# Kernel optimization log

Measured on AMD Instinct MI355X. Metric: run time of the kernel, lower is better.

The kernel has to match this reference:

```python
"""One inference step of a hybrid diffusion / flow-matching trunk (DEPTH layers) for two groups of requests sharing the same weights.

Layer pattern: even layers = RWKV-7 time mixing (head group A) and gated DeltaNet (head group B) as parallel head groups (one combined input projection, one output projection); odd layers = multi-scale pooling mixer. Every layer then has a SwiGLU FFN. Each sub-layer: RMSNorm -> adaLN (shift, scale) -> mixer -> gated residual. One final RMSNorm.

Inputs:
  x_prompt    (BATCH, SEQ, D_MODEL)           context tokens of new requests (modulated by c_ctx)
  x_sample    (DEC_BATCH, DEC_SEQ, D_MODEL)   noisy latent tokens, grid width GRID_W
  state_rwkv  (DEC_BATCH, N_AB, 2, H_A, HEAD_A, HEAD_A)   final context RWKV-7 states [fwd, bwd], (value, key) layout
  state_delta (DEC_BATCH, N_AB, 2, H_B, HEAD_B, HEAD_B)   final context gated-DeltaNet states [fwd, bwd], (key, value) layout
  c (DEC_BATCH, D_MODEL) conditioning, c_ctx (D_MODEL,) learned context modulation vector, then weights.
Outputs (tuple):
  y_prompt        (BATCH, SEQ, D_MODEL)
  y_sample        (DEC_BATCH, DEC_SEQ, D_MODEL)
  new_state_rwkv  (BATCH, N_AB, 2, H_A, HEAD_A, HEAD_A)
  new_state_delta (BATCH, N_AB, 2, H_B, HEAD_B, HEAD_B)
"""
import jax, jax.numpy as jnp
from jax import lax
import numpy as np

D_MODEL = 2048
BATCH = 16
SEQ = 256
DEPTH = 4
DEC_BATCH = 8
DEC_SEQ = 1024

GRID_W = 64
N_AB = (DEPTH + 1) // 2
N_POOL = DEPTH // 2
C_A = D_MODEL // 2
HEAD_A = 64
H_A = C_A // HEAD_A
DECAY_LORA = 64
ICLR_LORA = 64
GATE_LORA = 160
C_B = D_MODEL // 2
HEAD_B = 128
H_B = C_B // HEAD_B
CONV_W = 3
CHUNK = 64
C_PA = 3 * C_A + 2 * DECAY_LORA + 2 * ICLR_LORA + GATE_LORA
C_PB = 4 * C_B + 4 * H_B
C_IN = C_PA + C_PB
POOL_WINDOWS = (2, 4, 8, 16)
N_POOL_GROUPS = 4
C_G = D_MODEL // N_POOL_GROUPS
D_FF = ((8 * D_MODEL + 3 * 256 - 1) // (3 * 256)) * 256
RMS_EPS = 1e-6
GN_EPS = 64e-5


def _rmsnorm(x, w):
    xf = x.astype(jnp.float32)
    y = xf * lax.rsqrt(jnp.mean(xf * xf, -1, keepdims=True) + RMS_EPS)
    return (y * w.astype(jnp.float32)).astype(x.dtype)


def _l2norm(x, eps):
    return x * lax.rsqrt(jnp.sum(x * x, -1, keepdims=True) + eps)


def _from_prev(x, axis):
    pad = [(0, 0)] * x.ndim
    pad[axis] = (1, 0)
    return lax.slice_in_dim(jnp.pad(x, pad), 0, x.shape[axis], axis=axis)


def _from_next(x, axis):
    pad = [(0, 0)] * x.ndim
    pad[axis] = (0, 1)
    return lax.slice_in_dim(jnp.pad(x, pad), 1, x.shape[axis] + 1, axis=axis)


def _token_shift(p, grid):
    b, t, ch = p.shape
    if grid:
        rows = t // GRID_W
        p4 = p.reshape(b, rows, GRID_W, ch // 4, 4)
        s = jnp.stack([_from_prev(p4[..., 0], 2), _from_next(p4[..., 1], 2),
                       _from_prev(p4[..., 2], 1), _from_next(p4[..., 3], 1)], -1)
    else:
        p2 = p.reshape(b, t, ch // 2, 2)
        s = jnp.stack([_from_prev(p2[..., 0], 1), _from_next(p2[..., 1], 1)], -1)
    return s.reshape(b, t, ch)


def _centred_dwconv(x, w):
    t = x.shape[1]
    half = CONV_W // 2
    xp = jnp.pad(x, ((0, 0), (half, CONV_W - 1 - half), (0, 0)))
    return sum(xp[:, j:j + t] * w[j] for j in range(CONV_W))


def _groupnorm_heads(y, w, b):
    mu = jnp.mean(y, -1, keepdims=True)
    var = jnp.mean(jnp.square(y - mu), -1, keepdims=True)
    return (y - mu) * lax.rsqrt(var + GN_EPS) * w + b


def _rwkv7_scan(r, w, k, v, a, bb, s0, reverse):
    def step(S, inp):
        r_t, w_t, k_t, v_t, a_t, b_t = inp
        sa = jnp.einsum('bhvk,bhk->bhv', S, a_t)
        S = S * w_t[:, :, None, :] + sa[..., None] * b_t[:, :, None, :] + v_t[..., None] * k_t[:, :, None, :]
        return S, jnp.einsum('bhvk,bhk->bhv', S, r_t)
    xs = tuple(jnp.moveaxis(z, 1, 0) for z in (r, w, k, v, a, bb))
    S, ys = lax.scan(step, s0, xs, reverse=reverse)
    return jnp.moveaxis(ys, 0, 1), S


def _gdn_chunked(q, k, v, g, beta, s0):
    bn, t, h, dk = q.shape
    dv = v.shape[-1]
    n = t // CHUNK

    def blk(z):
        return jnp.moveaxis(z.reshape(bn, n, CHUNK, *z.shape[2:]), 3, 2)
    q = blk(q) * (dk ** -0.5)
    k = blk(k)
    v = blk(v)
    beta = blk(beta)
    g = jnp.cumsum(blk(g), axis=-1)
    idx = jnp.arange(CHUNK)
    incl = idx[:, None] >= idx[None, :]
    strict = idx[:, None] > idx[None, :]
    decay = jnp.exp(jnp.where(incl, g[..., :, None] - g[..., None, :], -jnp.inf))
    kb = k * beta[..., None]
    lmat = jnp.einsum('bnhik,bnhjk->bnhij', kb, k) * decay * strict
    amat = lmat + jnp.eye(CHUNK, dtype=lmat.dtype)
    rhs = jnp.concatenate([v * beta[..., None], kb * jnp.exp(g)[..., None]], -1)
    sol = lax.linalg.triangular_solve(amat, rhs, left_side=True, lower=True, unit_diagonal=True)
    u, wy = sol[..., :dv], sol[..., dv:]
    attn = jnp.einsum('bnhik,bnhjk->bnhij', q, k) * decay
    qg = q * jnp.exp(g)[..., None]
    g_last = g[..., -1]
    k_dec = k * jnp.exp(g_last[..., None] - g)[..., None]

    def step(S, inp):
        qg_c, w_c, u_c, attn_c, kd_c, gl_c = inp
        v_new = u_c - jnp.einsum('bhck,bhkv->bhcv', w_c, S)
        o = jnp.einsum('bhck,bhkv->bhcv', qg_c, S) + jnp.einsum('bhij,bhjv->bhiv', attn_c, v_new)
        S = S * jnp.exp(gl_c)[..., None, None] + jnp.einsum('bhck,bhcv->bhkv', kd_c, v_new)
        return S, o
    xs = tuple(jnp.moveaxis(z, 1, 0) for z in (qg, wy, u, attn, k_dec, g_last))
    S, o = lax.scan(step, s0, xs)
    o = jnp.transpose(o, (1, 0, 3, 2, 4)).reshape(bn, t, h, dv)
    return o, S


def _mixer_ab(h, grid, s_rwkv0, s_delta0, w_in, w_out, mu, w0, w2, a0, a2, g2, k_k, k_a, r_k,
              ln_w, ln_b, conv_w, a_log, dt_bias, gn_w):
    f32 = jnp.float32
    b, t, _ = h.shape
    p = h @ w_in
    pa = p[..., :C_PA]
    pa = (pa + (_token_shift(pa, grid) - pa) * mu).astype(f32)
    r, k, v, w_lo, a_lo, g_lo = jnp.split(
        pa, [C_A, 2 * C_A, 3 * C_A, 3 * C_A + 2 * DECAY_LORA, 3 * C_A + 2 * DECAY_LORA + 2 * ICLR_LORA], -1)
    w_lo = jnp.tanh(w_lo.reshape(b, t, 2, DECAY_LORA))
    a_lo = a_lo.reshape(b, t, 2, ICLR_LORA)
    w_log = -jax.nn.softplus(-(w0 + jnp.einsum('btdr,drc->btdc', w_lo, w2))) - 0.5
    decay = jnp.exp(-jnp.exp(w_log))
    iclr = jax.nn.sigmoid(a0 + jnp.einsum('btdr,drc->btdc', a_lo, a2))
    gate = jax.nn.sigmoid(g_lo) @ g2

    def heads(z):
        return z.reshape(b, t, H_A, HEAD_A)
    kk = _l2norm(heads(k * k_k), 1e-12)
    rh, vh = heads(r), heads(v)
    lnw, lnb = ln_w.reshape(H_A, HEAD_A), ln_b.reshape(H_A, HEAD_A)
    ys, fin_a = [], []
    for d in range(2):
        k_d = heads(k * (1 + (iclr[:, :, d] - 1) * k_a))
        y_d, s_d = _rwkv7_scan(rh, heads(decay[:, :, d]), k_d, vh, -kk, kk * heads(iclr[:, :, d]),
                               s_rwkv0[:, d].astype(f32), d == 1)
        ys.append(_groupnorm_heads(y_d, lnw, lnb) + jnp.sum(rh * k_d * r_k, -1, keepdims=True) * vh)
        fin_a.append(s_d)
    o_a = (ys[0] + ys[1]).reshape(b, t, C_A) * gate
    pb = p[..., C_PA:]
    qkv = jax.nn.silu(_centred_dwconv(pb[..., :3 * C_B], conv_w)).astype(f32)
    qd, kd, vd = jnp.split(qkv, 3, -1)
    qd = _l2norm(qd.reshape(b, t, H_B, HEAD_B), 1e-6)
    kd = _l2norm(kd.reshape(b, t, H_B, HEAD_B), 1e-6)
    vd = vd.reshape(b, t, H_B, HEAD_B)
    z = pb[..., 3 * C_B:4 * C_B].astype(f32).reshape(b, t, H_B, HEAD_B)
    beta = jax.nn.sigmoid(pb[..., 4 * C_B:4 * C_B + 2 * H_B].astype(f32)).reshape(b, t, 2, H_B)
    alpha = pb[..., 4 * C_B + 2 * H_B:].astype(f32).reshape(b, t, 2, H_B)
    g_log = -jnp.exp(a_log) * jax.nn.softplus(alpha + dt_bias)
    o_f, s_f = _gdn_chunked(qd, kd, vd, g_log[:, :, 0], beta[:, :, 0], s_delta0[:, 0].astype(f32))
    fl = lambda u_: jnp.flip(u_, 1)
    o_r, s_r = _gdn_chunked(fl(qd), fl(kd), fl(vd), fl(g_log[:, :, 1]), fl(beta[:, :, 1]),
                            s_delta0[:, 1].astype(f32))
    o_bd = o_f + fl(o_r)
    o_bd = o_bd * lax.rsqrt(jnp.mean(o_bd * o_bd, -1, keepdims=True) + RMS_EPS) * gn_w * jax.nn.silu(z)
    o_b = o_bd.reshape(b, t, C_B)
    out = jnp.concatenate([o_a, o_b], -1).astype(h.dtype) @ w_out
    return out, jnp.stack(fin_a, 1).astype(h.dtype), jnp.stack([s_f, s_r], 1).astype(h.dtype)


def _multiscale_pool(h, w_pool, scale):
    f32 = jnp.float32
    b, t, _ = h.shape
    hf = h.astype(f32)
    cs = jnp.pad(jnp.cumsum(hf, 1), ((0, 0), (1, 0), (0, 0)))
    pos = jnp.arange(t)
    means = []
    for gi, win in enumerate(POOL_WINDOWS):
        lo = jnp.clip(pos - win // 2, 0, t)
        hi = jnp.clip(pos - win // 2 + win, 0, t)
        cg = cs[..., gi * C_G:(gi + 1) * C_G]
        s = jnp.take(cg, hi, axis=1) - jnp.take(cg, lo, axis=1)
        means.append(s / (hi - lo).astype(f32)[:, None])
    p = jnp.stack(means, 2) - hf.reshape(b, t, N_POOL_GROUPS, C_G)
    y = jnp.einsum('btgc,gce->btge', p, w_pool).reshape(b, t, D_MODEL)
    return (y * scale).astype(h.dtype)


def _swiglu(h, wg, wu, wd):
    return (jax.nn.silu(h @ wg) * (h @ wu)) @ wd


def _trunk(x, cond, grid, s_rwkv0, s_delta0, shared, ab, pool, keep_state):
    mod_w, mod_b, norm_mix_w, norm_ffn_w, norm_final_w, w_gate, w_up, w_down = shared
    pool_w, pool_scale = pool
    cond_act = jax.nn.silu(cond)
    st_r, st_d = [], []
    for l in range(DEPTH):
        mod = (cond_act @ mod_w[l] + mod_b[l]).reshape(cond.shape[0], 1, 6, D_MODEL)
        shift_m, scale_m, gate_m, shift_f, scale_f, gate_f = (mod[:, :, j] for j in range(6))
        h = _rmsnorm(x, norm_mix_w[l]) * (1 + scale_m) + shift_m
        i = l // 2
        if l % 2 == 0:
            out, s_r, s_d = _mixer_ab(h, grid, s_rwkv0[:, i], s_delta0[:, i], *(prm[i] for prm in ab))
            if keep_state:
                st_r.append(s_r)
                st_d.append(s_d)
        else:
            out = _multiscale_pool(h, pool_w[i], pool_scale[i])
        x = x + gate_m * out
        h = _rmsnorm(x, norm_ffn_w[l]) * (1 + scale_f) + shift_f
        x = x + gate_f * _swiglu(h, w_gate[l], w_up[l], w_down[l])
    y = _rmsnorm(x, norm_final_w)
    if keep_state:
        return y, jnp.stack(st_r, 1), jnp.stack(st_d, 1)
    return y, None, None


def setup_inputs(seed: int = 0) -> dict:
    key = jax.random.key(seed)
    ks = iter(jax.random.split(key, 48))
    f32 = jnp.float32
    D = D_MODEL

    def nrm(shape, s):
        return jax.random.normal(next(ks), shape, f32) * s

    def uni(shape, lo, hi):
        return jax.random.uniform(next(ks), shape, f32, minval=lo, maxval=hi)

    dt = jnp.exp(uni((N_AB, 2, H_B), float(np.log(1e-3)), float(np.log(1e-1))))
    return {
        'x_prompt': nrm((BATCH, SEQ, D), 1.0),
        'x_sample': nrm((DEC_BATCH, DEC_SEQ, D), 1.0),
        'state_rwkv': nrm((DEC_BATCH, N_AB, 2, H_A, HEAD_A, HEAD_A), 1.0),
        'state_delta': nrm((DEC_BATCH, N_AB, 2, H_B, HEAD_B, HEAD_B), 0.3),
        'c': nrm((DEC_BATCH, D), 1.0),
        'c_ctx': nrm((D,), 1.0),
        'mod_w': nrm((DEPTH, D, 6 * D), 0.5 * D ** -0.5),
        'mod_b': nrm((DEPTH, 6 * D), 0.02),
        'norm_mix_w': 1.0 + nrm((DEPTH, D), 0.05),
        'norm_ffn_w': 1.0 + nrm((DEPTH, D), 0.05),
        'norm_final_w': 1.0 + nrm((D,), 0.05),
        'ab_w_in': nrm((N_AB, D, C_IN), D ** -0.5),
        'ab_w_out': nrm((N_AB, C_A + C_B, D), (C_A + C_B) ** -0.5),
        'rwkv_mu': uni((N_AB, C_PA), 0.0, 1.0),
        'rwkv_w0': uni((N_AB, 2, C_A), -6.0, -1.0),
        'rwkv_w2': nrm((N_AB, 2, DECAY_LORA, C_A), 0.1 * DECAY_LORA ** -0.5),
        'rwkv_a0': nrm((N_AB, 2, C_A), 0.1),
        'rwkv_a2': nrm((N_AB, 2, ICLR_LORA, C_A), 0.5 * ICLR_LORA ** -0.5),
        'rwkv_g2': nrm((N_AB, GATE_LORA, C_A), GATE_LORA ** -0.5),
        'rwkv_k_k': 0.85 + nrm((N_AB, C_A), 0.05),
        'rwkv_k_a': 1.0 + nrm((N_AB, C_A), 0.05),
        'rwkv_r_k': nrm((N_AB, H_A, HEAD_A), 0.1),
        'rwkv_ln_w': 1.0 + nrm((N_AB, C_A), 0.05),
        'rwkv_ln_b': nrm((N_AB, C_A), 0.01),
        'gdn_conv_w': nrm((N_AB, CONV_W, 3 * C_B), CONV_W ** -0.5),
        'gdn_a_log': jnp.log(uni((N_AB, 2, H_B), 1.0, 16.0)),
        'gdn_dt_bias': dt + jnp.log(-jnp.expm1(-dt)),
        'gdn_norm_w': 1.0 + nrm((N_AB, HEAD_B), 0.05),
        'pool_w': nrm((N_POOL, N_POOL_GROUPS, C_G, C_G), C_G ** -0.5),
        'pool_scale': 1.0 + nrm((N_POOL, D), 0.1),
        'ffn_w_gate': nrm((DEPTH, D, D_FF), D ** -0.5),
        'ffn_w_up': nrm((DEPTH, D, D_FF), D ** -0.5),
        'ffn_w_down': nrm((DEPTH, D_FF, D), D_FF ** -0.5),
    }


def reference(x_prompt, x_sample, state_rwkv, state_delta, c, c_ctx, mod_w, mod_b, norm_mix_w,
              norm_ffn_w, norm_final_w, ab_w_in, ab_w_out, rwkv_mu, rwkv_w0, rwkv_w2, rwkv_a0, rwkv_a2,
              rwkv_g2, rwkv_k_k, rwkv_k_a, rwkv_r_k, rwkv_ln_w, rwkv_ln_b, gdn_conv_w, gdn_a_log,
              gdn_dt_bias, gdn_norm_w, pool_w, pool_scale, ffn_w_gate, ffn_w_up, ffn_w_down):
    shared = (mod_w, mod_b, norm_mix_w, norm_ffn_w, norm_final_w, ffn_w_gate, ffn_w_up, ffn_w_down)
    ab = (ab_w_in, ab_w_out, rwkv_mu, rwkv_w0, rwkv_w2, rwkv_a0, rwkv_a2, rwkv_g2, rwkv_k_k, rwkv_k_a,
          rwkv_r_k, rwkv_ln_w, rwkv_ln_b, gdn_conv_w, gdn_a_log, gdn_dt_bias, gdn_norm_w)
    pool = (pool_w, pool_scale)
    bp = x_prompt.shape[0]
    zero_r = jnp.zeros((bp, N_AB, 2, H_A, HEAD_A, HEAD_A), x_prompt.dtype)
    zero_d = jnp.zeros((bp, N_AB, 2, H_B, HEAD_B, HEAD_B), x_prompt.dtype)
    y_prompt, new_state_rwkv, new_state_delta = _trunk(x_prompt, c_ctx[None, :], False, zero_r, zero_d,
                                                       shared, ab, pool, True)
    y_sample, _, _ = _trunk(x_sample, c, True, state_rwkv, state_delta, shared, ab, pool, False)
    return (y_prompt, y_sample, new_state_rwkv, new_state_delta)
```

## Files before the change

kernel.hip:

```cpp
#include <hip/hip_runtime.h>
#include <cstdio>
#include <cstdint>

namespace pg8 {
#define PG8_LAS __attribute__((address_space(3)))
typedef unsigned short bf16_t;
typedef short bf16x8 __attribute__((ext_vector_type(8)));
typedef float f32x4 __attribute__((ext_vector_type(4)));
typedef unsigned u32x4 __attribute__((ext_vector_type(4)));
constexpr int BM = 256, BK = 64, HALF = 128, HTB = HALF * BK * 2  , STAGE_BYTES = 8 * HTB, NXCD = 8, WGM = 8;

__host__ __device__ __forceinline__ int lds_byte(int r, int c) { const int st = (r >> 4) * 2 + (c >> 5), rr = r & 15, cc = c & 31, ob = rr * 64 + cc * 2; return st * 1024 + (ob ^ (((ob >> 9) & 1) << 5)); }
__host__ __device__ __forceinline__ void stage_rc(int b, int& R, int& C) { const int st = b / 1024, sb = b % 1024, swz = sb ^ (((sb >> 9) & 1) << 5); R = (st >> 1) * 16 + swz / 64; C = (st & 1) * 32 + (swz % 64) / 2; }
__host__ __device__ __forceinline__ int perm32(int rho) { const int n = rho >> 4, i = rho & 15; return 8 * (i >> 2) + 4 * n + (i & 3); }

struct Unit { int pm, pn; };
struct Gemm { const bf16_t* A; const bf16_t* Bt; int M, N, K, lda, ldb, gsh, gk; };

struct StaticOrder {
    int nM, nN, nwg, G, c;
    __host__ __device__ void init(int M, int N, int G_, int c_) { nM = M / BM; nN = N / BM; nwg = nM * nN; G = G_; c = c_; }
    __host__ __device__ bool next(int i, Unit& u) const {
        const long L = (long)i * G + c; if (L >= nwg) return false;
        int wgid = (int)L; { const int q = nwg / NXCD, r = nwg % NXCD, xcd = wgid % NXCD, off = wgid / NXCD; wgid = (xcd < r ? xcd * (q + 1) : r * (q + 1) + (xcd - r) * q) + off; }
        const int nig = WGM * nN, gid = wgid / nig, fm = gid * WGM, gsz = (nM - fm) < WGM ? (nM - fm) : WGM;
        u.pm = fm + ((wgid % nig) % gsz); u.pn = (wgid % nig) / gsz; return true;
    }
    __device__ __forceinline__ void a_ready(const Unit&) const {}
    __device__ __forceinline__ void done(const Unit&) const {}
};

__device__ __forceinline__ unsigned cvt_pk_bf16(float lo, float hi) { unsigned r; asm volatile("v_cvt_pk_bf16_f32 %0, %1, %2" : "=v"(r) : "v"(lo), "v"(hi)); return r; }

__device__ __forceinline__ int cond_of_panel(int pm) { return pm < 16 ? 0 : 1 + ((pm - 16) >> 2); }

struct EpiBf16 {
    static constexpr bool PERM = true, AFTER_DRAIN = false;
    bf16_t* O; int ldc;
    __device__ __forceinline__ void operator()(const f32x4 (&acc)[2][2][4][2], const Unit& u, int wr, int wc, int fr, int fq) const {
        const int row0 = u.pm * BM + wr * 64 + fr; const int col0 = u.pn * BM + wc * 32 + 8 * fq;
#pragma unroll
        for (int ai = 0; ai < 2; ++ai)
#pragma unroll
            for (int m = 0; m < 4; ++m) { bf16_t* rowp = O + (size_t)(row0 + ai * HALF + m * 16) * ldc + col0;
#pragma unroll
                for (int bj = 0; bj < 2; ++bj) { const f32x4 v0 = acc[ai][bj][m][0], v1 = acc[ai][bj][m][1];
                    u32x4 w; w.x = cvt_pk_bf16(v0[0], v0[1]); w.y = cvt_pk_bf16(v0[2], v0[3]); w.z = cvt_pk_bf16(v1[0], v1[1]); w.w = cvt_pk_bf16(v1[2], v1[3]);
                    *(u32x4*)(rowp + bj * HALF) = w; } }
    }
};
struct EpiSwiGLU {
    static constexpr bool PERM = true, AFTER_DRAIN = false;
    bf16_t* O; int ldc;
    __device__ __forceinline__ void operator()(const f32x4 (&acc)[2][2][4][2], const Unit& u, int wr, int wc, int fr, int fq) const {
        const int row0 = u.pm * BM + wr * 64 + fr; const int col0 = u.pn * HALF + wc * 32 + 8 * fq;
#pragma unroll
        for (int ai = 0; ai < 2; ++ai)
#pragma unroll
            for (int m = 0; m < 4; ++m) { bf16_t* rowp = O + (size_t)(row0 + ai * HALF + m * 16) * ldc + col0;
                float o[8];
#pragma unroll
                for (int n = 0; n < 2; ++n)
#pragma unroll
                    for (int e = 0; e < 4; ++e) { const float gte = acc[ai][0][m][n][e], up = acc[ai][1][m][n][e]; o[n * 4 + e] = gte * __builtin_amdgcn_rcpf(1.0f + __expf(-gte)) * up; }
                u32x4 w; w.x = cvt_pk_bf16(o[0], o[1]); w.y = cvt_pk_bf16(o[2], o[3]); w.z = cvt_pk_bf16(o[4], o[5]); w.w = cvt_pk_bf16(o[6], o[7]);
                *(u32x4*)rowp = w; }
    }
};
struct EpiResid {
    static constexpr bool PERM = false, AFTER_DRAIN = false;
    const float* xin_p; const float* xin_s; float* xout; const float* gate  ; const float* cscale;
    __device__ __forceinline__ void operator()(const f32x4 (&acc)[2][2][4][2], const Unit& u, int wr, int wc, int fr, int fq) const {
        const int row0 = u.pm * BM + wr * 64 + fr, col0 = u.pn * BM + wc * 32 + 4 * fq;
        const float* gp = gate + (size_t)cond_of_panel(u.pm) * 12288 + col0;
        f32x4 gv[2][2];
#pragma unroll
        for (int bj = 0; bj < 2; ++bj)
#pragma unroll
            for (int n = 0; n < 2; ++n) { gv[bj][n] = *(const f32x4*)(gp + bj * HALF + n * 16); if (cscale) gv[bj][n] = gv[bj][n] * *(const f32x4*)(cscale + col0 + bj * HALF + n * 16); }
#pragma unroll
        for (int ai = 0; ai < 2; ++ai)
#pragma unroll
            for (int m = 0; m < 4; ++m) { const int row = row0 + ai * HALF + m * 16;
                const float* xi = xin_p ? (row < 4096 ? xin_p + (size_t)row * 2048 : xin_s + (size_t)(row - 4096) * 2048) : xout + (size_t)row * 2048;
                float* xo = xout + (size_t)row * 2048;
#pragma unroll
                for (int bj = 0; bj < 2; ++bj)
#pragma unroll
                    for (int n = 0; n < 2; ++n) { const f32x4 xv = *(const f32x4*)(xi + col0 + bj * HALF + n * 16); *(f32x4*)(xo + col0 + bj * HALF + n * 16) = xv + gv[bj][n] * acc[ai][bj][m][n]; } }
    }
};

template <class Epi, class Sched, bool ALIGN_EPI = false, bool SP2 = false>
__device__ __forceinline__ void gemm_phase(PG8_LAS unsigned char* lds, const Gemm g, const Sched& S, const Epi& E) {
    const int tid = threadIdx.x, wid = __builtin_amdgcn_readfirstlane(tid >> 6), lane = tid & 63, wr = wid >> 2, wc = wid & 3, fr = lane & 15, fq = lane >> 4;
    const int K = g.K, nt = K / BK;
    unsigned voffA[2], voffB[2];
#pragma unroll
    for (int i = 0; i < 2; ++i) { int R, C; stage_rc(tid * 16 + i * 8192, R, C); const int Rb = Epi::PERM ? ((R & ~31) + perm32(R & 31)) : R;
        voffA[i] = (unsigned)(R * g.lda + C) * 2u; voffB[i] = (unsigned)(Rb * g.ldb + C) * 2u; }
    const size_t kstep = (size_t)(BK * 2);
    const size_t hstepA = (size_t)HALF * g.lda * 2, hstepB = (size_t)HALF * g.ldb * 2;
    const size_t tstepA = 2 * hstepA, tstepB = 2 * hstepB;
    const unsigned ldsw = (unsigned)wid * 1024u;
    const int aoff = lds_byte(wr * 64 + fr, fq * 8), boff = lds_byte(wc * 32 + fr, fq * 8);
#define PG8_SA(b, h) (((b) * 2 + (h)) * HTB)
#define PG8_SB(b, h) ((4 + (b) * 2 + (h)) * HTB)
#define PG8_STAGE(bufoff, gbase, voff) do { _Pragma("unroll") for (int _i = 0; _i < 2; ++_i) \
        __builtin_amdgcn_global_load_lds((const unsigned*)((const char*)(gbase) + (voff)[_i]), (PG8_LAS unsigned*)(lds + (bufoff) + ldsw + _i * 8192), 16, 0, 0); } while (0)
#define PG8_LDA(dst, b, h) do { _Pragma("unroll") for (int m = 0; m < 4; ++m) _Pragma("unroll") for (int k = 0; k < 2; ++k) dst[m][k] = *(const PG8_LAS bf16x8*)(lds + PG8_SA(b, h) + aoff + m * 2048 + k * 1024); } while (0)
#define PG8_LDB(dst, b, h) do { _Pragma("unroll") for (int n = 0; n < 2; ++n) _Pragma("unroll") for (int k = 0; k < 2; ++k) dst[n][k] = *(const PG8_LAS bf16x8*)(lds + PG8_SB(b, h) + boff + n * 2048 + k * 1024); } while (0)
#define PG8_MMA(ai, bj, At, Bt) do { __builtin_amdgcn_s_setprio(1); _Pragma("unroll") for (int m = 0; m < 4; ++m) _Pragma("unroll") for (int n = 0; n < 2; ++n) _Pragma("unroll") for (int k = 0; k < 2; ++k) \
        acc[ai][bj][m][n] = __builtin_amdgcn_mfma_f32_16x16x32_bf16(Bt[n][k], At[m][k], acc[ai][bj][m][n], 0, 0, 0); __builtin_amdgcn_s_setprio(0); } while (0)
#define PG8_WAIT_V(n) asm volatile("s_waitcnt vmcnt(" #n ")" ::: "memory")
#define PG8_WAIT_L(n) asm volatile("s_waitcnt lgkmcnt(" #n ")" ::: "memory")
#define PG8_BAR __builtin_amdgcn_s_barrier()
#define PG8_SCHED __builtin_amdgcn_sched_barrier(0)
    Unit cur, nxt; int ui = 0;
    if (!S.next(0, cur)) return;
    f32x4 acc[2][2][4][2];
#pragma unroll
    for (int a = 0; a < 2; ++a)
#pragma unroll
        for (int b = 0; b < 2; ++b)
#pragma unroll
            for (int m = 0; m < 4; ++m)
#pragma unroll
                for (int n = 0; n < 2; ++n) acc[a][b][m][n] = (f32x4){0.f, 0.f, 0.f, 0.f};
    bf16x8 At[4][2], B0[2][2], B1[2][2];
    const char* cA = (const char*)g.A + (size_t)cur.pm * tstepA + (size_t)((cur.pn >> g.gsh) * g.gk) * 2; const char* cB = (const char*)g.Bt + (size_t)cur.pn * tstepB;
    S.a_ready(cur);
    if constexpr (SP2) {
        PG8_STAGE(PG8_SB(0, 0), cB, voffB); PG8_STAGE(PG8_SB(0, 1), cB + hstepB, voffB); PG8_STAGE(PG8_SA(0, 0), cA, voffA); PG8_STAGE(PG8_SA(0, 1), cA + hstepA, voffA);
        if (wr == 1) PG8_BAR;
        PG8_WAIT_V(2); PG8_BAR;
        PG8_STAGE(PG8_SB(1, 0), cB + kstep, voffB); PG8_STAGE(PG8_SA(1, 0), cA + kstep, voffA); PG8_STAGE(PG8_SB(1, 1), cB + hstepB + kstep, voffB);
        PG8_WAIT_V(6); PG8_BAR;
    } else {
        PG8_STAGE(PG8_SB(0, 0), cB, voffB); PG8_STAGE(PG8_SA(0, 0), cA, voffA); PG8_STAGE(PG8_SB(0, 1), cB + hstepB, voffB); PG8_STAGE(PG8_SA(0, 1), cA + hstepA, voffA);
        if (wr == 1) PG8_BAR;
        PG8_WAIT_V(4); PG8_BAR;
        PG8_STAGE(PG8_SB(1, 0), cB + kstep, voffB); PG8_STAGE(PG8_SA(1, 0), cA + kstep, voffA); PG8_STAGE(PG8_SB(1, 1), cB + hstepB + kstep, voffB);
        PG8_WAIT_V(6); PG8_BAR;
    }
    for (;;) {
        const bool has_next = S.next(ui + 1, nxt);
        const char* nA = has_next ? (const char*)g.A + (size_t)nxt.pm * tstepA + (size_t)((nxt.pn >> g.gsh) * g.gk) * 2 : cA; const char* nB = has_next ? (const char*)g.Bt + (size_t)nxt.pn * tstepB : cB;
        for (int t = 0; t < nt; t += 2) {
            const bool last = (t == nt - 2);
            const char* a1 = cA + (size_t)(t + 1) * kstep;
            const char* a2 = last ? nA : cA + (size_t)(t + 2) * kstep; const char* b2 = last ? nB : cB + (size_t)(t + 2) * kstep;
            const char* a3 = a2 + kstep; const char* b3 = b2 + kstep;
            if (last && has_next) S.a_ready(nxt);
            if constexpr (SP2) {
            PG8_LDB(B0, 0, 0); PG8_LDB(B1, 0, 1); PG8_SCHED; PG8_LDA(At, 0, 0); PG8_STAGE(PG8_SA(1, 1), a1 + hstepA, voffA);
            PG8_WAIT_V(8); PG8_WAIT_L(0); PG8_BAR; PG8_MMA(0, 0, At, B0); PG8_MMA(0, 1, At, B1); PG8_BAR; PG8_SCHED;
            PG8_LDA(At, 0, 1); PG8_STAGE(PG8_SB(0, 0), b2, voffB); PG8_STAGE(PG8_SB(0, 1), b2 + hstepB, voffB); PG8_STAGE(PG8_SA(0, 0), a2, voffA);
            PG8_WAIT_V(8); PG8_WAIT_L(0); PG8_BAR; PG8_MMA(1, 0, At, B0); PG8_MMA(1, 1, At, B1); PG8_BAR; PG8_SCHED;
            PG8_LDB(B0, 1, 0); PG8_LDB(B1, 1, 1); PG8_SCHED; PG8_LDA(At, 1, 0); PG8_STAGE(PG8_SA(0, 1), a2 + hstepA, voffA);
            PG8_WAIT_V(8); PG8_WAIT_L(0); PG8_BAR; PG8_MMA(0, 0, At, B0); PG8_MMA(0, 1, At, B1); PG8_BAR; PG8_SCHED;
            PG8_LDA(At, 1, 1); PG8_STAGE(PG8_SB(1, 0), b3, voffB); PG8_STAGE(PG8_SB(1, 1), b3 + hstepB, voffB); PG8_STAGE(PG8_SA(1, 0), a3, voffA);
            PG8_WAIT_V(8); PG8_WAIT_L(0); PG8_BAR; PG8_MMA(1, 0, At, B0); PG8_MMA(1, 1, At, B1); PG8_BAR; PG8_SCHED;
            } else {
            PG8_LDB(B0, 0, 0); PG8_SCHED; PG8_LDA(At, 0, 0); PG8_STAGE(PG8_SA(1, 1), a1 + hstepA, voffA);
            PG8_WAIT_L(8); PG8_BAR; PG8_WAIT_L(0); PG8_MMA(0, 0, At, B0); PG8_BAR; PG8_SCHED;
            PG8_LDB(B1, 0, 1); PG8_STAGE(PG8_SB(0, 0), b2, voffB);
            PG8_BAR; PG8_WAIT_L(0); PG8_MMA(0, 1, At, B1); PG8_BAR;
            PG8_LDA(At, 0, 1); PG8_STAGE(PG8_SA(0, 0), a2, voffA);
            PG8_BAR; PG8_WAIT_L(0); PG8_MMA(1, 0, At, B0); PG8_BAR; PG8_SCHED;
            PG8_STAGE(PG8_SB(0, 1), b2 + hstepB, voffB);
            PG8_WAIT_V(6); PG8_BAR; PG8_MMA(1, 1, At, B1); PG8_BAR;
            PG8_LDB(B0, 1, 0); PG8_SCHED; PG8_LDA(At, 1, 0); PG8_STAGE(PG8_SA(0, 1), a2 + hstepA, voffA);
            PG8_WAIT_L(8); PG8_BAR; PG8_WAIT_L(0); PG8_MMA(0, 0, At, B0); PG8_BAR; PG8_SCHED;
            PG8_LDB(B1, 1, 1); PG8_STAGE(PG8_SB(1, 0), b3, voffB);
            PG8_BAR; PG8_WAIT_L(0); PG8_MMA(0, 1, At, B1); PG8_BAR;
            PG8_LDA(At, 1, 1); PG8_STAGE(PG8_SA(1, 0), a3, voffA);
            PG8_BAR; PG8_WAIT_L(0); PG8_MMA(1, 0, At, B0); PG8_BAR; PG8_SCHED;
            PG8_STAGE(PG8_SB(1, 1), b3 + hstepB, voffB);
            PG8_WAIT_V(6); PG8_BAR; PG8_MMA(1, 1, At, B1); PG8_BAR;
            }
        }
        if constexpr (ALIGN_EPI) { if (wr == 0) PG8_BAR; }
        if constexpr (!Epi::AFTER_DRAIN) { E(acc, cur, wr, wc, fr, fq); S.done(cur); }
        if (!has_next) break;
#pragma unroll
        for (int a = 0; a < 2; ++a)
#pragma unroll
            for (int b = 0; b < 2; ++b)
#pragma unroll
                for (int m = 0; m < 4; ++m)
#pragma unroll
                    for (int n = 0; n < 2; ++n) acc[a][b][m][n] = (f32x4){0.f, 0.f, 0.f, 0.f};
        cur = nxt; cA = nA; cB = nB; ++ui;
        if constexpr (ALIGN_EPI) { if (wr == 1) PG8_BAR; }
    }
    PG8_WAIT_V(0);
    if constexpr (!ALIGN_EPI) { if (wr == 0) PG8_BAR; }
    PG8_BAR;
    if constexpr (Epi::AFTER_DRAIN) { E.fused(acc, cur, wr, wc, fr, fq, lds, wid, lane); S.done(cur); }
#undef PG8_SA
#undef PG8_SB
#undef PG8_STAGE
#undef PG8_LDA
#undef PG8_LDB
#undef PG8_MMA
#undef PG8_WAIT_V
#undef PG8_WAIT_L
#undef PG8_BAR
#undef PG8_SCHED
}
}

constexpr int D = 2048, NTOK = 12288, NPROMPT = 4096, DFF = 5632, PW = 7680  , CPA = 3488;
constexpr int NWAVES = 8, NTHR = 512;
constexpr int PC_GDN = 3072, PC_Z = 6144, PC_LORA = 7168, PC_BETA = 7584, PC_ALPHA = 7600;
constexpr float RMS_EPS = 1e-6f, GN_EPS = 64e-5f;

constexpr size_t MiB = 1u << 20;
constexpr size_t WS_CTL = 0, CTL_ZERO_BYTES = 1 * MiB;
constexpr size_t WS_MOD = 1 * MiB;
constexpr size_t WS_WIN = 3 * MiB;
constexpr size_t WS_WOUT = 63 * MiB;
constexpr size_t WS_WGU = 79 * MiB;
constexpr size_t WS_WDN = 255 * MiB;
constexpr size_t WS_WPOOL = 343 * MiB;
constexpr size_t WS_H = 347 * MiB;
constexpr size_t WS_O = 395 * MiB;
constexpr size_t WS_P = 443 * MiB;
constexpr size_t WS_SC = 623 * MiB;
constexpr size_t SC_ONE = 48 * MiB;
constexpr size_t WS_Y = 1247 * MiB;
constexpr size_t WS_SMALL = 1439 * MiB;
constexpr size_t WS_LORA = 1443 * MiB;
constexpr size_t WS_END = 1445 * MiB;
constexpr int CW_BAR = 4096;

constexpr int LDS_STAGE = 131072, LDS_MISC = LDS_STAGE + 320, LDS_BYTES = 147456;

#define GAS __attribute__((address_space(1)))
#define LAS __attribute__((address_space(3)))
typedef unsigned short bf16;
typedef unsigned v4u __attribute__((ext_vector_type(4)));
typedef unsigned v2u __attribute__((ext_vector_type(2)));
typedef float f32x4 __attribute__((ext_vector_type(4)));
typedef float f32x2 __attribute__((ext_vector_type(2)));
#define LDS_WAIT() asm volatile("s_waitcnt lgkmcnt(0)" ::: "memory")

__device__ __forceinline__ unsigned f2bf(float f) { unsigned u = __builtin_bit_cast(unsigned, f); return (u + 0x7fffu + ((u >> 16) & 1u)) >> 16; }
__device__ __forceinline__ unsigned pk2(float lo, float hi) { return f2bf(lo) | (f2bf(hi) << 16); }
__device__ __forceinline__ float bf2f(bf16 b) { return __builtin_bit_cast(float, (unsigned)b << 16); }
__device__ __forceinline__ float bflo(unsigned w) { return __builtin_bit_cast(float, w << 16); }
__device__ __forceinline__ float bfhi(unsigned w) { return __builtin_bit_cast(float, w & 0xffff0000u); }
__device__ __forceinline__ float sigmoidf_(float x) { return 1.0f / (1.0f + __expf(-x)); }
__device__ __forceinline__ float siluf_(float x) { return x / (1.0f + __expf(-x)); }
__device__ __forceinline__ float softplusf_(float x) { return x > 20.f ? x : log1pf(__expf(x)); }
__device__ __forceinline__ float wave_sum(float v) {
#pragma unroll
    for (int o = 1; o < 64; o <<= 1) v += __shfl_xor(v, o);
    return v;
}
__device__ __forceinline__ int opaque_tid() { int t = threadIdx.x; asm volatile("" : "+v"(t)); return t; }
__device__ __forceinline__ float rdl(float v, int k) { return __builtin_bit_cast(float, __builtin_amdgcn_readlane(__builtin_bit_cast(int, v), k)); }

#define XB_TMO      128
#define XB_XCNT(j)  (256  + 64 * (j))
#define XB_XSUB(j)  (1280 + 64 * (j))
#define XB_XGEN(j)  (2304 + 64 * (j))
#define XB_TOP      3328
#define XB_TOPGEN   3392
#define XCD_BAR_WORDS 3456
#define XB_SPIN_CAP (1u << 18)
__device__ __forceinline__ unsigned xb_ld(unsigned* p)              { return __hip_atomic_load(p, __ATOMIC_RELAXED, __HIP_MEMORY_SCOPE_AGENT); }
__device__ __forceinline__ unsigned xb_add(unsigned* p, unsigned v) { return __hip_atomic_fetch_add(p, v, __ATOMIC_RELAXED, __HIP_MEMORY_SCOPE_AGENT); }
__device__ __forceinline__ unsigned xb_xcc_id() { return (unsigned)__builtin_amdgcn_s_getreg((3 << 11) | 20) & 0xFu; }
#define XB_SPIN(cond, bar) do { unsigned _sp = 0; while (cond) { __builtin_amdgcn_s_sleep(1); \
    if ((++_sp & 255u) == 0u) { if (xb_ld(&(bar)[XB_TMO])) break; if (_sp > XB_SPIN_CAP) { atomicAdd(&(bar)[XB_TMO], 1u); break; } } } } while (0)
struct XcdBarrier { unsigned* bar; unsigned x; volatile LAS unsigned* st; };
__device__ __forceinline__ XcdBarrier xcd_barrier_post(unsigned* bar, volatile LAS unsigned* st) {
    XcdBarrier b; b.bar = bar; b.x = xb_xcc_id(); b.st = st;
    if (threadIdx.x == 0) (void)xb_add(&bar[XB_XCNT(b.x)], 1u);
    return b;
}
__device__ __forceinline__ void xcd_barrier_complete(unsigned* bar, unsigned x, unsigned& nloc, unsigned& nx) {
    const unsigned G = gridDim.x * gridDim.y * gridDim.z;
    unsigned sum, cnt, mine, sp = 0u;
    for (;;) {
        sum = 0u; cnt = 0u; mine = 0u;
#pragma unroll
        for (unsigned j = 0; j < 16; ++j) { const unsigned c = xb_ld(&bar[XB_XCNT(j)]); sum += c; cnt += (c > 0u) ? 1u : 0u; mine = (j == x) ? c : mine; }
        if (sum == G) break;
        __builtin_amdgcn_s_sleep(1);
        if ((++sp & 255u) == 0u) { if (xb_ld(&bar[XB_TMO])) break; if (sp > XB_SPIN_CAP) { atomicAdd(&bar[XB_TMO], 1u); break; } }
    }
    nloc = mine > 0u ? mine : 1u; nx = cnt > 0u ? cnt : 1u;
}
__device__ __forceinline__ void xcd_barrier(const XcdBarrier& b) {
    asm volatile("s_waitcnt vmcnt(0)" ::: "memory");
    __syncthreads();
    if (threadIdx.x == 0) {
        unsigned* bar = b.bar;
        __builtin_amdgcn_s_waitcnt(0);
        unsigned nloc = b.st[0], nx = b.st[1];
        if (nloc == 0u) { xcd_barrier_complete(bar, b.x, nloc, nx); b.st[0] = nloc; b.st[1] = nx; }
        const unsigned old = xb_add(&bar[XB_XSUB(b.x)], 1u);
        const unsigned gen = old / nloc;
        if (old + 1u == (gen + 1u) * nloc) {
            __builtin_amdgcn_fence(__ATOMIC_RELEASE, "agent");
            asm volatile("s_waitcnt vmcnt(0)" ::: "memory");
            const unsigned og = xb_add(&bar[XB_TOP], 1u);
            const unsigned tg = og / nx;
            if (og + 1u == (tg + 1u) * nx) xb_add(&bar[XB_TOPGEN], 1u);
            else XB_SPIN(xb_ld(&bar[XB_TOPGEN]) == tg, bar);
            __builtin_amdgcn_fence(__ATOMIC_ACQUIRE, "agent");
            xb_add(&bar[XB_XGEN(b.x)], 1u);
            asm volatile("s_waitcnt vmcnt(0)" ::: "memory");
        } else {
            XB_SPIN(xb_ld(&bar[XB_XGEN(b.x)]) == gen, bar);
            __builtin_amdgcn_fence(__ATOMIC_ACQUIRE, "agent");
            asm volatile("s_waitcnt vmcnt(0)" ::: "memory");
        }
    }
    __syncthreads();
}

enum { I_XP = 0, I_XS, I_SRW, I_SDL, I_C, I_CCTX, I_MODW, I_MODB, I_NMIX, I_NFFN, I_NFIN, I_WIN, I_WOUT, I_MU, I_W0, I_W2, I_A0, I_A2, I_G2, I_KK, I_KA, I_RK, I_LNW, I_LNB,
       I_CONVW, I_ALOG, I_DTB, I_GNW, I_POOLW, I_POOLS, I_WG, I_WU, I_WD, N_IN };
struct Args { const float* in[N_IN]; float* out; unsigned char* ws; int ph_lo, ph_hi; };
constexpr size_t OUT_SRW = (size_t)NTOK * D, OUT_SDL = OUT_SRW + (size_t)16 * 2 * 2 * 16 * 64 * 64;

__device__ __forceinline__ void conv_item(const float* W, int K, int N, bf16* WT, int drow0, LAS float* scr, int kb, int nb, int lane) {
    const int k0 = 64 * kb, n0 = 32 * nb;
#pragma unroll 8
    for (int i = 0; i < 32; ++i) { const int kk = 2 * i + (lane >> 5); scr[kk * 33 + (lane & 31)] = W[(size_t)(k0 + kk) * N + n0 + (lane & 31)]; }
    LDS_WAIT(); asm volatile("" ::: "memory");
    const int c = lane & 7;
#pragma unroll
    for (int j = 0; j < 4; ++j) { const int n = (lane >> 3) + 8 * j; const LAS float* s = scr + (8 * c) * 33 + n;
        v4u o; o.x = pk2(s[0 * 33], s[1 * 33]); o.y = pk2(s[2 * 33], s[3 * 33]); o.z = pk2(s[4 * 33], s[5 * 33]); o.w = pk2(s[6 * 33], s[7 * 33]);
        *(v4u*)(WT + (size_t)(drow0 + n) * K + k0 + 8 * c) = o; }
    LDS_WAIT(); asm volatile("" ::: "memory");
}
__device__ __forceinline__ int win_row(int n) { return n < 3072 ? n : (n < CPA ? PC_LORA + (n - 3072) : (n < CPA + 4096 ? PC_GDN + (n - CPA) : n)); }

__device__ __forceinline__ void ph_pre(const Args& a, LAS unsigned char* lds) {
    const int tid = opaque_tid(), lane = tid & 63, wave = __builtin_amdgcn_readfirstlane(tid >> 6);
    const int G = gridDim.x;
    LAS float* ca = (LAS float*)lds;
    LAS float* red = (LAS float*)(lds + 2048 * 9 * 4);
    for (int i = tid; i < 9 * 2048; i += NTHR) { const int c = i / 2048, k = i - c * 2048; const float v = c == 0 ? a.in[I_CCTX][k] : a.in[I_C][(c - 1) * 2048 + k]; ca[k * 9 + c] = siluf_(v); }
    __syncthreads();
    float* MOD = (float*)(a.ws + WS_MOD);
    for (int task = blockIdx.x; task < 4 * 96; task += G) {
        const int l = task / 96, cb = task - l * 96;
        const float* wp = a.in[I_MODW] + ((size_t)l * 2048 + wave * 256) * 12288 + cb * 128 + lane * 2;
        float acc[9][2];
#pragma unroll
        for (int c = 0; c < 9; ++c) { acc[c][0] = 0.f; acc[c][1] = 0.f; }
        for (int k8 = 0; k8 < 256; k8 += 8) {
            f32x2 wv[8];
#pragma unroll
            for (int j = 0; j < 8; ++j) wv[j] = *(const f32x2*)(wp + (size_t)(k8 + j) * 12288);
#pragma unroll
            for (int j = 0; j < 8; ++j) { const LAS float* cp = ca + (wave * 256 + k8 + j) * 9;
#pragma unroll
                for (int c = 0; c < 9; ++c) { const float s = cp[c]; acc[c][0] += s * wv[j].x; acc[c][1] += s * wv[j].y; } }
        }
#pragma unroll
        for (int c = 0; c < 9; ++c) { red[(wave * 18 + c * 2) * 64 + lane] = acc[c][0]; red[(wave * 18 + c * 2 + 1) * 64 + lane] = acc[c][1]; }
        __syncthreads();
        for (int o = tid; o < 9 * 128; o += NTHR) { const int c = o >> 7, col = o & 127, ln = col >> 1, j = col & 1; float s = a.in[I_MODB][l * 12288 + cb * 128 + col];
#pragma unroll
            for (int w = 0; w < 8; ++w) s += red[(w * 18 + c * 2 + j) * 64 + ln];
            MOD[((size_t)l * 9 + c) * 12288 + cb * 128 + col] = s; }
        __syncthreads();
    }
    __syncthreads();
    LAS float* scr = (LAS float*)(lds + wave * 16384);
    const int gw = blockIdx.x * NWAVES + wave, NGW = G * NWAVES;
    bf16* WIN = (bf16*)(a.ws + WS_WIN); bf16* WOUT = (bf16*)(a.ws + WS_WOUT); bf16* WGU = (bf16*)(a.ws + WS_WGU); bf16* WDN = (bf16*)(a.ws + WS_WDN); bf16* WPOOL = (bf16*)(a.ws + WS_WPOOL);
    constexpr int IT_WIN = 32 * 238, IT_WOUT = 32 * 64, IT_GU = 32 * 176, IT_DN = 88 * 64, IT_POOL = 8 * 16;
    constexpr int NITEMS = 2 * IT_WIN + 2 * IT_WOUT + 8 * IT_GU + 4 * IT_DN + 8 * IT_POOL;
    for (int it = gw; it < NITEMS; it += NGW) {
        int r = it;
        if (r < 2 * IT_WIN) { const int i = r / IT_WIN; r -= i * IT_WIN; const int kb = r / 238, nb = r - kb * 238;
            conv_item(a.in[I_WIN] + (size_t)i * 2048 * 7616, 2048, 7616, WIN + (size_t)i * PW * 2048, win_row(32 * nb), scr, kb, nb, lane); continue; } r -= 2 * IT_WIN;
        if (r < 2 * IT_WOUT) { const int i = r / IT_WOUT; r -= i * IT_WOUT; const int kb = r / 64, nb = r - kb * 64;
            conv_item(a.in[I_WOUT] + (size_t)i * 2048 * 2048, 2048, 2048, WOUT + (size_t)i * 2048 * 2048, 32 * nb, scr, kb, nb, lane); continue; } r -= 2 * IT_WOUT;
        if (r < 8 * IT_GU) { const int li = r / IT_GU; r -= li * IT_GU; const int l = li >> 1, up = li & 1; const int kb = r / 176, nb = r - kb * 176; const int n0 = 32 * nb;
            conv_item(a.in[up ? I_WU : I_WG] + (size_t)l * 2048 * DFF, 2048, DFF, WGU + (size_t)l * 11264 * 2048, (n0 >> 7) * 256 + up * 128 + (n0 & 127), scr, kb, nb, lane); continue; } r -= 8 * IT_GU;
        if (r < 4 * IT_DN) { const int l = r / IT_DN; r -= l * IT_DN; const int kb = r / 64, nb = r - kb * 64;
            conv_item(a.in[I_WD] + (size_t)l * DFF * 2048, DFF, 2048, WDN + (size_t)l * 2048 * DFF, 32 * nb, scr, kb, nb, lane); continue; } r -= 4 * IT_DN;
        { const int ig = r / IT_POOL; r -= ig * IT_POOL; const int kb = r / 16, nb = r - kb * 16;
            conv_item(a.in[I_POOLW] + (size_t)ig * 512 * 512, 512, 512, WPOOL + (size_t)ig * 512 * 512, 32 * nb, scr, kb, nb, lane); }
    }
    { bf16* LW = (bf16*)(a.ws + WS_LORA); const int gt = blockIdx.x * NTHR + tid, NGT = G * NTHR;
        for (int idx = gt; idx < 8 * 65536; idx += NGT) { const int mat = idx >> 16, n = (idx >> 6) & 1023, k = idx & 63;
            const float v = (mat < 4 ? a.in[I_W2] : a.in[I_A2])[((size_t)(mat & 3) * 64 + k) * 1024 + n]; LW[idx] = (bf16)f2bf(v); }
        for (int idx = gt; idx < 2 * 1024 * 160; idx += NGT) { const int i2 = idx / (1024 * 160), r = idx - i2 * 1024 * 160, n = r / 160, k = r - n * 160;
            LW[8 * 65536 + idx] = (bf16)f2bf(a.in[I_G2][((size_t)i2 * 160 + k) * 1024 + n]); } }
    for (int r = gw; r < 128; r += NGW) { bf16* row = WIN + ((size_t)(r >> 6) * PW + 7616 + (r & 63)) * 2048; const v4u z = {0u, 0u, 0u, 0u};
#pragma unroll
        for (int j = 0; j < 4; ++j) *(v4u*)(row + (j * 64 + lane) * 8) = z; }
}

__device__ __forceinline__ void ph_norm(const Args& a, int l, int which) {
    const int tid = opaque_tid(), lane = tid & 63, wave = __builtin_amdgcn_readfirstlane(tid >> 6);
    const int gw = blockIdx.x * NWAVES + wave, NGW = gridDim.x * NWAVES;
    const float* nw = a.in[which ? I_NFFN : I_NMIX] + l * 2048;
    const float* MOD = (const float*)(a.ws + WS_MOD) + (size_t)l * 9 * 12288;
    bf16* H = (bf16*)(a.ws + WS_H);
    const bool from_in = (l == 0 && which == 0);
    for (int m = gw; m < NTOK; m += NGW) {
        const float* xr = from_in ? (m < NPROMPT ? a.in[I_XP] + (size_t)m * D : a.in[I_XS] + (size_t)(m - NPROMPT) * D) : a.out + (size_t)m * D;
        const int cond = m < NPROMPT ? 0 : 1 + ((m - NPROMPT) >> 10);
        const float* sh = MOD + (size_t)cond * 12288 + (which ? 3 : 0) * 2048; const float* sc = sh + 2048;
        f32x4 v[8]; float s = 0.f;
#pragma unroll
        for (int j = 0; j < 8; ++j) { v[j] = *(const f32x4*)(xr + 4 * lane + 256 * j); s += (v[j].x * v[j].x + v[j].y * v[j].y) + (v[j].z * v[j].z + v[j].w * v[j].w); }
        const float rstd = 1.0f / sqrtf(wave_sum(s) * (1.0f / D) + RMS_EPS);
#pragma unroll
        for (int j = 0; j < 8; ++j) { const int c = 4 * lane + 256 * j; const f32x4 w = *(const f32x4*)(nw + c), s1 = *(const f32x4*)(sc + c), s0 = *(const f32x4*)(sh + c);
            const f32x4 y = (v[j] * rstd) * w * (s1 + 1.0f) + s0;
            v2u o; o.x = pk2(y.x, y.y); o.y = pk2(y.z, y.w); *(v2u*)(H + (size_t)m * D + c) = o; }
    }
}
__device__ __forceinline__ void ph_final(const Args& a) {
    const int tid = opaque_tid(), lane = tid & 63, wave = __builtin_amdgcn_readfirstlane(tid >> 6);
    const int gw = blockIdx.x * NWAVES + wave, NGW = gridDim.x * NWAVES;
    const float* nw = a.in[I_NFIN];
    for (int m = gw; m < NTOK; m += NGW) {
        float* xr = a.out + (size_t)m * D;
        f32x4 v[8]; float s = 0.f;
#pragma unroll
        for (int j = 0; j < 8; ++j) { v[j] = *(const f32x4*)(xr + 4 * lane + 256 * j); s += (v[j].x * v[j].x + v[j].y * v[j].y) + (v[j].z * v[j].z + v[j].w * v[j].w); }
        const float rstd = 1.0f / sqrtf(wave_sum(s) * (1.0f / D) + RMS_EPS);
#pragma unroll
        for (int j = 0; j < 8; ++j) { const int c = 4 * lane + 256 * j; const f32x4 w = *(const f32x4*)(nw + c); *(f32x4*)(xr + c) = (v[j] * rstd) * w; }
    }
}
__device__ __forceinline__ void ph_pool(const Args& a) {
    const int tid = opaque_tid(), lane = tid & 63, wave = __builtin_amdgcn_readfirstlane(tid >> 6);
    const int gw = blockIdx.x * NWAVES + wave, NGW = gridDim.x * NWAVES;
    const bf16* H = (const bf16*)(a.ws + WS_H); bf16* O = (bf16*)(a.ws + WS_O);
    for (int m = gw; m < NTOK; m += NGW) {
        const bool samp = m >= NPROMPT; const int T = samp ? 1024 : 256; const int base = samp ? NPROMPT + (((m - NPROMPT) >> 10) << 10) : (m >> 8) << 8; const int t = m - base;
#pragma unroll
        for (int g = 0; g < 4; ++g) {
            const int win = 2 << g; int lo = t - win / 2, hi = lo + win; lo = lo < 0 ? 0 : lo; hi = hi > T ? T : hi;
            const int c = g * 512 + lane * 8;
            float s[8];
#pragma unroll
            for (int e = 0; e < 8; ++e) s[e] = 0.f;
            for (int r = lo; r < hi; ++r) { const v4u w = *(const v4u*)(H + (size_t)(base + r) * D + c);
                s[0] += bflo(w.x); s[1] += bfhi(w.x); s[2] += bflo(w.y); s[3] += bfhi(w.y); s[4] += bflo(w.z); s[5] += bfhi(w.z); s[6] += bflo(w.w); s[7] += bfhi(w.w); }
            const float inv = 1.0f / (float)(hi - lo);
            const v4u w = *(const v4u*)(H + (size_t)m * D + c);
            v4u o; o.x = pk2(s[0] * inv - bflo(w.x), s[1] * inv - bfhi(w.x)); o.y = pk2(s[2] * inv - bflo(w.y), s[3] * inv - bfhi(w.y));
            o.z = pk2(s[4] * inv - bflo(w.z), s[5] * inv - bfhi(w.z)); o.w = pk2(s[6] * inv - bflo(w.w), s[7] * inv - bfhi(w.w));
            *(v4u*)(O + (size_t)m * D + c) = o;
        }
    }
}

typedef short sfrag __attribute__((ext_vector_type(8)));
union Frag { sfrag v; unsigned u[4]; };
typedef __bf16 bf16x2_t __attribute__((ext_vector_type(2)));
__device__ __forceinline__ unsigned cvtpk(float lo, float hi) { const f32x2 v = {lo, hi}; return __builtin_bit_cast(unsigned, __builtin_convertvector(v, bf16x2_t)); }
__device__ __forceinline__ f32x4 mma(const Frag& A, const Frag& B, f32x4 C) { return __builtin_amdgcn_mfma_f32_16x16x32_bf16(A.v, B.v, C, 0, 0, 0); }
__device__ __forceinline__ Frag feed1(f32x4 d0) { Frag f; f.u[0] = cvtpk(d0.x, d0.y); f.u[1] = cvtpk(d0.z, d0.w); f.u[2] = 0u; f.u[3] = 0u; return f; }
__device__ __forceinline__ Frag feed2(f32x4 d0, f32x4 d1) { Frag f; f.u[0] = cvtpk(d0.x, d0.y); f.u[1] = cvtpk(d0.z, d0.w); f.u[2] = cvtpk(d1.x, d1.y); f.u[3] = cvtpk(d1.z, d1.w); return f; }
#define DPP_SHR(x, n, fill) __builtin_bit_cast(float, __builtin_amdgcn_update_dpp(__builtin_bit_cast(int, (float)(fill)), __builtin_bit_cast(int, (float)(x)), 0x110 + (n), 0xf, 0xf, false))
__device__ __forceinline__ float row_scan16(float x) { x += DPP_SHR(x, 1, 0.f); x += DPP_SHR(x, 2, 0.f); x += DPP_SHR(x, 4, 0.f); x += DPP_SHR(x, 8, 0.f); return x; }
#define DPP_ROR(x, n) __builtin_bit_cast(float, __builtin_amdgcn_update_dpp(0, __builtin_bit_cast(int, (float)(x)), 0x120 + (n), 0xf, 0xf, false))
__device__ __forceinline__ float row_sum16(float x) { x += DPP_ROR(x, 8); x += DPP_ROR(x, 4); x += DPP_ROR(x, 2); x += DPP_ROR(x, 1); return x; }
__device__ __forceinline__ float lane_get(float x, int src) { return __builtin_bit_cast(float, __builtin_amdgcn_ds_bpermute(src << 2, __builtin_bit_cast(int, x))); }
constexpr f32x4 F4Z = {0.f, 0.f, 0.f, 0.f};
__device__ __forceinline__ f32x4 tri_inv_T(f32x4 dL, f32x4 dLT, f32x4 eye) {
    const Frag fL = feed1(dL), fLT = feed1(dLT);
    const f32x4 L2 = mma(fLT, fL, F4Z), L2T = mma(fL, fLT, F4Z);
    const Frag f2 = feed1(L2), f2T = feed1(L2T);
    const f32x4 L4 = mma(f2T, f2, F4Z), L4T = mma(f2, f2T, F4Z);
    const f32x4 L8 = mma(feed1(L4T), feed1(L4), F4Z);
    const f32x4 R1 = mma(feed1(L2 + eye), feed1(dLT + eye), F4Z);
    const f32x4 R2 = mma(feed1(L4 + eye), feed1(R1), F4Z);
    return mma(feed1(L8 + eye), feed1(R2), F4Z);
}

__device__ __forceinline__ void rwkv_task(const Args& a, int i, int s, int h, int d, int lane, LAS float* wscr) {
    constexpr size_t S1 = (size_t)NTOK * 1024;
    const bf16* RW = (const bf16*)(a.ws + WS_SC);
    bf16* YS = (bf16*)(a.ws + WS_Y) + d * S1;
    const float* BON = (const float*)(a.ws + WS_SMALL);
    const float* lnw = a.in[I_LNW] + i * 1024 + h * 64; const float* lnb = a.in[I_LNB] + i * 1024 + h * 64;
    const int T = s < 16 ? 256 : 1024; const int row0 = s < 16 ? s * 256 : NPROMPT + (s - 16) * 1024;
    const int c = lane & 15, q = lane >> 4;
    f32x4 S[4][4];
    if (s >= 16) { const float* s0 = a.in[I_SRW] + ((((size_t)(s - 16) * 2 + i) * 2 + d) * 16 + h) * 4096;
#pragma unroll
        for (int kt = 0; kt < 4; ++kt)
#pragma unroll
            for (int vt = 0; vt < 4; ++vt) S[kt][vt] = *(const f32x4*)(s0 + (16 * vt + c) * 64 + 16 * kt + 4 * q); }
    else {
#pragma unroll
        for (int kt = 0; kt < 4; ++kt)
#pragma unroll
            for (int vt = 0; vt < 4; ++vt) S[kt][vt] = F4Z; }
    Frag sel[2];
#pragma unroll
    for (int p = 0; p < 2; ++p)
#pragma unroll
        for (int j = 0; j < 4; ++j) { const int e0 = 2 * j - 4 * p; const bool on = ((lane >> 2) & 3) == q && (e0 == (lane & 3) || e0 + 1 == (lane & 3)) && (j >> 1) == p;
            sel[p].u[j] = on ? (((lane & 1) == 0) ? 0x00003F80u : 0x3F800000u) : 0u; }
    bool mlt[4], mle[4]; f32x4 eye;
#pragma unroll
    for (int n = 0; n < 4; ++n) { mlt[n] = (4 * q + n) < c; mle[n] = (4 * q + n) <= c; eye[n] = (4 * q + n) == c ? 1.f : 0.f; }
    const int nch = T >> 4;
    const int kof = (3 + d) * 64, bof = (5 + d) * 64, lof = (7 + d) * 64;
    v2u nr[4], na[4], nk[4], nb[4], nlw[4], nv[4];
    for (int ch = 0; ch < nch; ++ch) {
        { const int tok = d ? T - 1 - (16 * ch + c) : 16 * ch + c; const bf16* rw = RW + ((size_t)(row0 + tok) * 16 + h) * 576 + 4 * q;
#pragma unroll
            for (int g = 0; g < 4; ++g) { nr[g] = *(const v2u*)(rw + 16 * g); na[g] = *(const v2u*)(rw + 64 + 16 * g); nk[g] = *(const v2u*)(rw + kof + 16 * g); nb[g] = *(const v2u*)(rw + bof + 16 * g); nlw[g] = *(const v2u*)(rw + lof + 16 * g); nv[g] = *(const v2u*)(rw + 128 + 16 * g); } }
        Frag f_at[2], f_rt[2], f_bt[2], f_kt[2], f_bh[2], f_kh[2], f_v[2];
#pragma unroll
        for (int g = 0; g < 4; ++g) {
            const int ks = g >> 1, hf = g & 1;
            float lw_[4] = {bflo(nlw[g].x), bfhi(nlw[g].x), bflo(nlw[g].y), bfhi(nlw[g].y)};
            float r_[4] = {bflo(nr[g].x), bfhi(nr[g].x), bflo(nr[g].y), bfhi(nr[g].y)}, a_[4] = {bflo(na[g].x), bfhi(na[g].x), bflo(na[g].y), bfhi(na[g].y)};
            float k_[4] = {bflo(nk[g].x), bfhi(nk[g].x), bflo(nk[g].y), bfhi(nk[g].y)}, b_[4] = {bflo(nb[g].x), bfhi(nb[g].x), bflo(nb[g].y), bfhi(nb[g].y)};
            float at[4], rt[4], bt[4], kt[4], bh[4], kh[4];
#pragma unroll
            for (int n = 0; n < 4; ++n) {
                const float G = row_scan16(lw_[n]); const float E1 = __builtin_amdgcn_exp2f(G), E2 = __builtin_amdgcn_rcpf(E1); const float E3 = DPP_SHR(E1, 1, 1.0f);
                const float ec = lane_get(E1, (lane & 48) | 15); wscr[(g * 4 + n) * 64 + lane] = ec;
                at[n] = a_[n] * E3; rt[n] = r_[n] * E1; bt[n] = b_[n] * E2; kt[n] = k_[n] * E2; bh[n] = bt[n] * ec; kh[n] = kt[n] * ec;
            }
            f_at[ks].u[2 * hf] = cvtpk(at[0], at[1]); f_at[ks].u[2 * hf + 1] = cvtpk(at[2], at[3]); f_rt[ks].u[2 * hf] = cvtpk(rt[0], rt[1]); f_rt[ks].u[2 * hf + 1] = cvtpk(rt[2], rt[3]);
            f_bt[ks].u[2 * hf] = cvtpk(bt[0], bt[1]); f_bt[ks].u[2 * hf + 1] = cvtpk(bt[2], bt[3]); f_kt[ks].u[2 * hf] = cvtpk(kt[0], kt[1]); f_kt[ks].u[2 * hf + 1] = cvtpk(kt[2], kt[3]);
            f_bh[ks].u[2 * hf] = cvtpk(bh[0], bh[1]); f_bh[ks].u[2 * hf + 1] = cvtpk(bh[2], bh[3]); f_kh[ks].u[2 * hf] = cvtpk(kh[0], kh[1]); f_kh[ks].u[2 * hf + 1] = cvtpk(kh[2], kh[3]);
            f_v[ks].u[2 * hf] = nv[g].x; f_v[ks].u[2 * hf + 1] = nv[g].y;
            __builtin_amdgcn_sched_barrier(0);
        }
        v2u pV[4]; LAS v4u* sBK = (LAS v4u*)(wscr + 1024);
#pragma unroll
        for (int g = 0; g < 4; ++g) { const f32x4 dv = mma(f_v[g >> 1], sel[g & 1], F4Z); pV[g].x = cvtpk(dv.x, dv.y); pV[g].y = cvtpk(dv.z, dv.w);
            const Frag fb = feed2(mma(f_bh[g >> 1], sel[g & 1], F4Z), mma(f_kh[g >> 1], sel[g & 1], F4Z)); sBK[g * 64 + lane] = (v4u){fb.u[0], fb.u[1], fb.u[2], fb.u[3]}; }
        __builtin_amdgcn_sched_barrier(0);
        f32x4 dLab = mma(f_at[1], f_bt[1], mma(f_at[0], f_bt[0], F4Z));
        f32x4 dLabT = mma(f_bt[1], f_at[1], mma(f_bt[0], f_at[0], F4Z));
        f32x4 dLakT = mma(f_kt[1], f_at[1], mma(f_kt[0], f_at[0], F4Z));
        f32x4 dArbT = mma(f_bt[1], f_rt[1], mma(f_bt[0], f_rt[0], F4Z));
        f32x4 dArkT = mma(f_kt[1], f_rt[1], mma(f_kt[0], f_rt[0], F4Z));
#pragma unroll
        for (int n = 0; n < 4; ++n) { dLab[n] = (c < 4 * q + n) ? dLab[n] : 0.f; dLabT[n] = mlt[n] ? dLabT[n] : 0.f; dLakT[n] = mlt[n] ? dLakT[n] : 0.f; dArbT[n] = mle[n] ? dArbT[n] : 0.f; dArkT[n] = mle[n] ? dArkT[n] : 0.f; }
        const Frag fTT = feed1(tri_inv_T(dLab, dLabT, eye)), fLakT = feed1(dLakT), fArbT = feed1(dArbT), fArkT = feed1(dArkT);
        __builtin_amdgcn_sched_barrier(0);
        v2u pSA[4];
        const int tokbase = 16 * ch + 4 * q;
#pragma unroll
        for (int vt = 0; vt < 4; ++vt) {
            const Frag fS0 = feed2(S[0][vt], S[1][vt]), fS1 = feed2(S[2][vt], S[3][vt]); Frag fV; fV.u[0] = pV[vt].x; fV.u[1] = pV[vt].y; fV.u[2] = 0u; fV.u[3] = 0u;
            f32x4 rhs = mma(f_at[1], fS1, mma(f_at[0], fS0, F4Z)); rhs = mma(fLakT, fV, rhs);
            const f32x4 sa = mma(fTT, feed1(rhs), F4Z); pSA[vt].x = cvtpk(sa.x, sa.y); pSA[vt].y = cvtpk(sa.z, sa.w);
            Frag fSA; fSA.u[0] = pSA[vt].x; fSA.u[1] = pSA[vt].y; fSA.u[2] = 0u; fSA.u[3] = 0u;
            f32x4 y = mma(f_rt[1], fS1, mma(f_rt[0], fS0, F4Z)); y = mma(fArbT, fSA, y); y = mma(fArkT, fV, y);
#pragma unroll
            for (int n = 0; n < 4; ++n) wscr[2048 + (vt * 4 + n) * 64 + lane] = y[n];
            __builtin_amdgcn_sched_barrier(0);
        }
#pragma unroll
        for (int vt = 0; vt < 4; ++vt) { Frag fB; fB.u[0] = pSA[vt].x; fB.u[1] = pSA[vt].y; fB.u[2] = pV[vt].x; fB.u[3] = pV[vt].y;
#pragma unroll
            for (int kt = 0; kt < 4; ++kt) { f32x4 cin;
#pragma unroll
                for (int n = 0; n < 4; ++n) cin[n] = S[kt][vt][n] * wscr[(kt * 4 + n) * 64 + lane];
                const v4u w = sBK[kt * 64 + lane]; Frag fbk; fbk.u[0] = w.x; fbk.u[1] = w.y; fbk.u[2] = w.z; fbk.u[3] = w.w;
                S[kt][vt] = mma(fbk, fB, cin); } }
        __builtin_amdgcn_sched_barrier(0);
        {
            float s1[4] = {0.f, 0.f, 0.f, 0.f}, s2[4] = {0.f, 0.f, 0.f, 0.f};
#pragma unroll
            for (int vt = 0; vt < 4; ++vt)
#pragma unroll
                for (int n = 0; n < 4; ++n) { const float yv = wscr[2048 + (vt * 4 + n) * 64 + lane]; s1[n] += yv; s2[n] += yv * yv; }
            float mean[4], rs[4], bon[4]; size_t orow[4];
#pragma unroll
            for (int n = 0; n < 4; ++n) { const float m1 = row_sum16(s1[n]) * (1.0f / 64.0f), m2 = row_sum16(s2[n]) * (1.0f / 64.0f); mean[n] = m1; rs[n] = 1.0f / sqrtf(fmaxf(m2 - m1 * m1, 0.f) + GN_EPS);
                const int t = tokbase + n; const int tok = d ? T - 1 - t : t; orow[n] = (size_t)(row0 + tok); bon[n] = BON[(orow[n] * 2 + d) * 16 + h]; }
#pragma unroll
            for (int vt = 0; vt < 4; ++vt) { const float lw_ = lnw[16 * vt + c], lb_ = lnb[16 * vt + c];
                const float vv[4] = {bflo(pV[vt].x), bfhi(pV[vt].x), bflo(pV[vt].y), bfhi(pV[vt].y)};
#pragma unroll
                for (int n = 0; n < 4; ++n) { const float yv = wscr[2048 + (vt * 4 + n) * 64 + lane];
                    YS[orow[n] * 1024 + h * 64 + 16 * vt + c] = (bf16)f2bf((yv - mean[n]) * rs[n] * lw_ + lb_ + bon[n] * vv[n]); } }
        }
    }
    if (s < 16) { float* so = a.out + OUT_SRW + ((((size_t)s * 2 + i) * 2 + d) * 16 + h) * 4096;
#pragma unroll
        for (int kt = 0; kt < 4; ++kt)
#pragma unroll
            for (int vt = 0; vt < 4; ++vt) *(f32x4*)(so + (16 * vt + c) * 64 + 16 * kt + 4 * q) = S[kt][vt]; }
}

__device__ __forceinline__ Frag scale_frag(const Frag& x, float sc) { Frag f;
#pragma unroll
    for (int j = 0; j < 4; ++j) f.u[j] = cvtpk(bflo(x.u[j]) * sc, bfhi(x.u[j]) * sc);
    return f; }
__device__ __forceinline__ void gdn_task(const Args& a, int i, int s, int h, int d, int vb, int lane, LAS float* wscr) {
    constexpr size_t S1 = (size_t)NTOK * 1024;
    const bf16* GD = (const bf16*)(a.ws + WS_SC) + 9 * S1;
    const float* BETA = (const float*)(a.ws + WS_SMALL) + (size_t)NTOK * 32; const float* GG = BETA + (size_t)NTOK * 16;
    bf16* O = (bf16*)(a.ws + WS_Y) + 2 * S1 + d * S1;
    const int T = s < 16 ? 256 : 1024; const int row0 = s < 16 ? s * 256 : NPROMPT + (s - 16) * 1024;
    const int c = lane & 15, q = lane >> 4;
    f32x4 S[8][2];
    if (s >= 16) { const float* s0 = a.in[I_SDL] + ((((size_t)(s - 16) * 2 + i) * 2 + d) * 8 + h) * 16384 + 32 * vb + c;
#pragma unroll
        for (int kt = 0; kt < 8; ++kt)
#pragma unroll
            for (int vt = 0; vt < 2; ++vt)
#pragma unroll
                for (int n = 0; n < 4; ++n) S[kt][vt][n] = s0[(16 * kt + 4 * q + n) * 128 + 16 * vt]; }
    else {
#pragma unroll
        for (int kt = 0; kt < 8; ++kt) { S[kt][0] = F4Z; S[kt][1] = F4Z; } }
    Frag sel[2];
#pragma unroll
    for (int p = 0; p < 2; ++p)
#pragma unroll
        for (int j = 0; j < 4; ++j) { const int e0 = 2 * j - 4 * p; const bool on = ((lane >> 2) & 3) == q && (e0 == (lane & 3) || e0 + 1 == (lane & 3)) && (j >> 1) == p;
            sel[p].u[j] = on ? (((lane & 1) == 0) ? 0x00003F80u : 0x3F800000u) : 0u; }
    f32x4 eye;
#pragma unroll
    for (int n = 0; n < 4; ++n) eye[n] = (4 * q + n) == c ? 1.f : 0.f;
    const int nch = T >> 4;
    Frag nk[4], nq[4], nv; float nbeta, ng;
    { const int tok = d ? T - 1 - c : c; const size_t row = row0 + tok; const bf16* gd = GD + (row * 8 + h) * 384 + 4 * q;
#pragma unroll
        for (int ks = 0; ks < 4; ++ks) { const v2u k0 = *(const v2u*)(gd + 128 + 32 * ks), k1 = *(const v2u*)(gd + 128 + 32 * ks + 16), q0 = *(const v2u*)(gd + 32 * ks), q1 = *(const v2u*)(gd + 32 * ks + 16);
            nk[ks].u[0] = k0.x; nk[ks].u[1] = k0.y; nk[ks].u[2] = k1.x; nk[ks].u[3] = k1.y; nq[ks].u[0] = q0.x; nq[ks].u[1] = q0.y; nq[ks].u[2] = q1.x; nq[ks].u[3] = q1.y; }
        { const v2u v0 = *(const v2u*)(gd + 256 + 32 * vb), v1 = *(const v2u*)(gd + 256 + 32 * vb + 16); nv.u[0] = v0.x; nv.u[1] = v0.y; nv.u[2] = v1.x; nv.u[3] = v1.y; }
        nbeta = BETA[row * 16 + d * 8 + h]; ng = GG[row * 16 + d * 8 + h]; }
    for (int ch = 0; ch < nch; ++ch) {
        const float beta = nbeta, gl = ng;
        const float G = row_scan16(gl); const float GC = lane_get(G, (lane & 48) | 15);
        float Grow[4], Brow[4];
#pragma unroll
        for (int n = 0; n < 4; ++n) { Grow[n] = lane_get(G, (lane & 48) | (4 * q + n)); Brow[n] = lane_get(beta, (lane & 48) | (4 * q + n)); }
        const float eG = __builtin_amdgcn_exp2f(G), eGCG = __builtin_amdgcn_exp2f(GC - G), eGC = __builtin_amdgcn_exp2f(GC);
        f32x4 dKK = F4Z, dKQ = F4Z;
#pragma unroll
        for (int ks = 0; ks < 4; ++ks) { dKK = mma(nk[ks], nk[ks], dKK); dKQ = mma(nk[ks], nq[ks], dKQ); }
        f32x4 dL, dLT, dAtT;
#pragma unroll
        for (int n = 0; n < 4; ++n) { const int r = 4 * q + n;
            const float eij = __builtin_amdgcn_exp2f(fminf(Grow[n] - G, 0.f)), eji = __builtin_amdgcn_exp2f(fminf(G - Grow[n], 0.f));
            dL[n] = (c < r) ? -Brow[n] * dKK[n] * eij : 0.f;
            dLT[n] = (r < c) ? -beta * dKK[n] * eji : 0.f;
            dAtT[n] = (r <= c) ? dKQ[n] * eji * 0.08838834764831845f : 0.f; }
        const Frag fTT = feed1(tri_inv_T(dL, dLT, eye)), fAtT = feed1(dAtT);
        f32x4 dV[2]; dV[0] = mma(nv, sel[0], F4Z); dV[1] = mma(nv, sel[1], F4Z);
        LAS v2u* sKd = (LAS v2u*)wscr;
#pragma unroll
        for (int ks = 0; ks < 4; ++ks) { const Frag kd = scale_frag(nk[ks], eGCG); const f32x4 t0 = mma(kd, sel[0], F4Z), t1 = mma(kd, sel[1], F4Z);
            sKd[(2 * ks) * 64 + lane] = (v2u){cvtpk(t0.x, t0.y), cvtpk(t0.z, t0.w)}; sKd[(2 * ks + 1) * 64 + lane] = (v2u){cvtpk(t1.x, t1.y), cvtpk(t1.z, t1.w)}; }
        Frag fX[4], fQg[4];
#pragma unroll
        for (int ks = 0; ks < 4; ++ks) { fX[ks] = scale_frag(nk[ks], beta * eG); fQg[ks] = scale_frag(nq[ks], eG * 0.08838834764831845f); }
        const int tokbase = 16 * ch + 4 * q;
#pragma unroll
        for (int vt = 0; vt < 2; ++vt) {
            f32x4 M = F4Z, o = F4Z;
#pragma unroll
            for (int ks = 0; ks < 4; ++ks) { const Frag fS = feed2(S[2 * ks][vt], S[2 * ks + 1][vt]); M = mma(fX[ks], fS, M); o = mma(fQg[ks], fS, o); }
            f32x4 rhs;
#pragma unroll
            for (int n = 0; n < 4; ++n) rhs[n] = Brow[n] * dV[vt][n] - M[n];
            const Frag fVn = feed1(mma(fTT, feed1(rhs), F4Z));
            o = mma(fAtT, fVn, o);
#pragma unroll
            for (int n = 0; n < 4; ++n) { const int t = tokbase + n; const int tok = d ? T - 1 - t : t; O[(size_t)(row0 + tok) * 1024 + h * 128 + 32 * vb + 16 * vt + c] = (bf16)f2bf(o[n]); }
#pragma unroll
            for (int kt = 0; kt < 8; ++kt) { const v2u w = sKd[kt * 64 + lane]; Frag fK; fK.u[0] = w.x; fK.u[1] = w.y; fK.u[2] = 0u; fK.u[3] = 0u; S[kt][vt] = mma(fK, fVn, S[kt][vt] * eGC); }
        }
        asm volatile("" ::: "memory");
        { const int chn = ch + 1 < nch ? ch + 1 : ch; const int tok = d ? T - 1 - (16 * chn + c) : 16 * chn + c; const size_t row = row0 + tok; const bf16* gd = GD + (row * 8 + h) * 384 + 4 * q;
#pragma unroll
            for (int ks = 0; ks < 4; ++ks) { const v2u k0 = *(const v2u*)(gd + 128 + 32 * ks), k1 = *(const v2u*)(gd + 128 + 32 * ks + 16), q0 = *(const v2u*)(gd + 32 * ks), q1 = *(const v2u*)(gd + 32 * ks + 16);
                nk[ks].u[0] = k0.x; nk[ks].u[1] = k0.y; nk[ks].u[2] = k1.x; nk[ks].u[3] = k1.y; nq[ks].u[0] = q0.x; nq[ks].u[1] = q0.y; nq[ks].u[2] = q1.x; nq[ks].u[3] = q1.y; }
            { const v2u v0 = *(const v2u*)(gd + 256 + 32 * vb), v1 = *(const v2u*)(gd + 256 + 32 * vb + 16); nv.u[0] = v0.x; nv.u[1] = v0.y; nv.u[2] = v1.x; nv.u[3] = v1.y; }
            nbeta = BETA[row * 16 + d * 8 + h]; ng = GG[row * 16 + d * 8 + h]; }
    }
    if (s < 16) { float* so = a.out + OUT_SDL + ((((size_t)s * 2 + i) * 2 + d) * 8 + h) * 16384 + 32 * vb + c;
#pragma unroll
        for (int kt = 0; kt < 8; ++kt)
#pragma unroll
            for (int vt = 0; vt < 2; ++vt)
#pragma unroll
                for (int n = 0; n < 4; ++n) so[(16 * kt + 4 * q + n) * 128 + 16 * vt] = S[kt][vt][n]; }
}
__device__ __forceinline__ void ph_scan(const Args& a, LAS unsigned char* lds, int i) {
    const int tid = opaque_tid(), lane = tid & 63, wave = __builtin_amdgcn_readfirstlane(tid >> 6);
    LAS float* wscr = (LAS float*)(lds + wave * 12288);
    const int G = gridDim.x;
    for (int task = wave * G + blockIdx.x; task < 2304; task += NWAVES * G) {
        if (task >= 256 && task < 512) { const int t = task - 256; rwkv_task(a, i, 16 + (t >> 5), (t & 31) >> 1, t & 1, lane, wscr); }
        else if (task >= 1024 && task < 1536) { const int t = task - 1024; rwkv_task(a, i, t >> 5, (t & 31) >> 1, t & 1, lane, wscr); }
    }
    asm volatile("" ::: "memory");
    for (int task = wave * G + blockIdx.x; task < 2304; task += NWAVES * G) {
        if (task < 256 || task >= 1536) { const int t = task < 256 ? task : task - 1536 + 256; const int s = t >> 6, r = t & 63; gdn_task(a, i, s, r >> 3, (r >> 2) & 1, r & 3, lane, wscr); }
        else if (task >= 512 && task < 1024) { const int t = task - 512; const int s = 16 + (t >> 6), r = t & 63; gdn_task(a, i, s, r >> 3, (r >> 2) & 1, r & 3, lane, wscr); }
    }
}
__device__ __forceinline__ void tok_info(int m, bool& samp, int& T, int& t) { samp = m >= NPROMPT; T = samp ? 1024 : 256; t = samp ? ((m - NPROMPT) & 1023) : (m & 255); }
__device__ __forceinline__ void shift_nb(bool samp, int T, int t, int n, int& dt, bool& valid) {
    if (!samp) { if (n & 1) { dt = 1; valid = t + 1 < T; } else { dt = -1; valid = t > 0; } }
    else { const int col = t & 63, row = t >> 6;
        if (n == 0) { dt = -1; valid = col > 0; } else if (n == 1) { dt = 1; valid = col < 63; } else if (n == 2) { dt = -64; valid = row > 0; } else { dt = 64; valid = row < 15; } }
}
constexpr int LA_LD = 424;
__device__ __forceinline__ void ph_prep(const Args& a, LAS unsigned char* lds, int i) {
    const int tid = opaque_tid(), lane = tid & 63, wave = __builtin_amdgcn_readfirstlane(tid >> 6);
    const int c = lane & 15, q = lane >> 4;
    const bf16* P = (const bf16*)(a.ws + WS_P);
    bf16* RW = (bf16*)(a.ws + WS_SC); constexpr size_t S1 = (size_t)NTOK * 1024;
    bf16* GD = RW + 9 * S1; float* GT = (float*)(RW + 12 * S1);
    float* BON = (float*)(a.ws + WS_SMALL); float* BETA = BON + (size_t)NTOK * 32; float* GG = BETA + (size_t)NTOK * 16;
    const float* MU = a.in[I_MU] + i * CPA;
    const bf16* W2T = (const bf16*)(a.ws + WS_LORA) + (size_t)i * 2 * 1024 * 64;
    const bf16* A2T = (const bf16*)(a.ws + WS_LORA) + (size_t)4 * 1024 * 64 + (size_t)i * 2 * 1024 * 64;
    const bf16* G2T = (const bf16*)(a.ws + WS_LORA) + (size_t)8 * 1024 * 64 + (size_t)i * 1024 * 160;
    LAS bf16* la = (LAS bf16*)lds;
    LAS float* lpar = (LAS float*)(lds + 40960);
    LAS float* lcw = (LAS float*)(lds + 40960 + 40960);
    for (int idx = tid; idx < 10 * 1024; idx += NTHR) { const int p = idx >> 10, ch = idx & 1023;
        const float v = p < 3 ? MU[p * 1024 + ch] : (p == 3 ? a.in[I_KK][i * 1024 + ch] : (p == 4 ? a.in[I_KA][i * 1024 + ch] : (p == 5 ? a.in[I_RK][i * 1024 + ch] : (p < 8 ? a.in[I_W0][(i * 2 + p - 6) * 1024 + ch] : a.in[I_A0][(i * 2 + p - 8) * 1024 + ch]))));
        lpar[idx] = v; }
    for (int idx = tid; idx < 3 * 3072; idx += NTHR) lcw[idx] = a.in[I_CONVW][(size_t)i * 3 * 3072 + idx];
    __syncthreads();
    for (int tile = blockIdx.x; tile < NTOK / 48; tile += gridDim.x) {
        const int m0 = tile * 48;
        for (int it = 0; it < 10; ++it) {
            float xv[4], xsv[4]; int jjv[4], ttv[4];
#pragma unroll
            for (int u = 0; u < 4; ++u) { const int idx = tid + NTHR * (4 * it + u); const bool ok = idx < 48 * 416; const int tt = ok ? idx / 416 : 0, jj = ok ? idx - tt * 416 : 0; jjv[u] = ok ? jj : -1; ttv[u] = tt;
                const int m = m0 + tt; bool samp; int T, t; tok_info(m, samp, T, t); int dt; bool valid; shift_nb(samp, T, t, jj & 3, dt, valid);
                xv[u] = bf2f(P[(size_t)m * PW + PC_LORA + jj]); xsv[u] = valid ? bf2f(P[(size_t)(m + dt) * PW + PC_LORA + jj]) : 0.f; }
#pragma unroll
            for (int u = 0; u < 4; ++u) { const int jj = jjv[u]; if (jj >= 0) { float v = xv[u] + (xsv[u] - xv[u]) * MU[3072 + jj];
                if (jj < 128) { const float e = __expf(2.0f * v); v = 1.0f - 2.0f / (e + 1.0f); } else if (jj >= 256) v = sigmoidf_(v);
                la[ttv[u] * LA_LD + jj] = (bf16)f2bf(v); } }
        }
        __syncthreads();
#pragma unroll 1
        for (int u = 0; u < 6; ++u) {
            const int hd = wave * 2 + u / 3, mt = u % 3; const int m = m0 + 16 * mt + c; bool samp; int T, t; tok_info(m, samp, T, t);
            int dtn[4]; bool vn[4];
#pragma unroll
            for (int n = 0; n < 4; ++n) shift_nb(samp, T, t, n, dtn[n], vn[n]);
            float r_[4][4], k_[4][4], v_[4][4]; float ss = 0.f;
#pragma unroll
            for (int nt = 0; nt < 4; ++nt) { const int ch = hd * 64 + 16 * nt + 4 * q; const bf16* pr = P + (size_t)m * PW + ch;
                const v2u wr = *(const v2u*)pr, wk = *(const v2u*)(pr + 1024), wv = *(const v2u*)(pr + 2048);
                const f32x4 mur = *(const LAS f32x4*)(lpar + ch), muk = *(const LAS f32x4*)(lpar + 1024 + ch), muv = *(const LAS f32x4*)(lpar + 2048 + ch), kkw = *(const LAS f32x4*)(lpar + 3072 + ch);
                const float xr[4] = {bflo(wr.x), bfhi(wr.x), bflo(wr.y), bfhi(wr.y)}, xk[4] = {bflo(wk.x), bfhi(wk.x), bflo(wk.y), bfhi(wk.y)}, xv[4] = {bflo(wv.x), bfhi(wv.x), bflo(wv.y), bfhi(wv.y)};
#pragma unroll
                for (int n = 0; n < 4; ++n) { const bf16* pn = pr + (long)dtn[n] * PW + n;
                    const float nr = vn[n] ? bf2f(pn[0]) : 0.f, nk = vn[n] ? bf2f(pn[1024]) : 0.f, nv = vn[n] ? bf2f(pn[2048]) : 0.f;
                    r_[nt][n] = xr[n] + (nr - xr[n]) * mur[n]; k_[nt][n] = xk[n] + (nk - xk[n]) * muk[n]; v_[nt][n] = xv[n] + (nv - xv[n]) * muv[n];
                    const float kkr = k_[nt][n] * kkw[n]; ss += kkr * kkr; } }
            ss += __shfl_xor(ss, 16); ss += __shfl_xor(ss, 32);
            const float kn = 1.0f / sqrtf(ss + 1e-12f);
            float bon0 = 0.f, bon1 = 0.f;
            const LAS bf16* lrow = la + (16 * mt + c) * LA_LD + 8 * q;
#pragma unroll
            for (int nt = 0; nt < 4; ++nt) {
                f32x4 wl0 = F4Z, wl1 = F4Z, al0 = F4Z, al1 = F4Z, gl = F4Z;
#pragma unroll
                for (int ks = 0; ks < 2; ++ks) {
                    const size_t wo = ((size_t)hd * 64 + 16 * nt + c) * 64 + 32 * ks + 8 * q;
                    Frag b, w; v4u x;
                    x = *(const LAS v4u*)(lrow + 32 * ks); b.u[0] = x.x; b.u[1] = x.y; b.u[2] = x.z; b.u[3] = x.w; x = *(const v4u*)(W2T + wo); w.u[0] = x.x; w.u[1] = x.y; w.u[2] = x.z; w.u[3] = x.w; wl0 = mma(w, b, wl0);
                    x = *(const LAS v4u*)(lrow + 64 + 32 * ks); b.u[0] = x.x; b.u[1] = x.y; b.u[2] = x.z; b.u[3] = x.w; x = *(const v4u*)(W2T + 65536 + wo); w.u[0] = x.x; w.u[1] = x.y; w.u[2] = x.z; w.u[3] = x.w; wl1 = mma(w, b, wl1);
                    x = *(const LAS v4u*)(lrow + 128 + 32 * ks); b.u[0] = x.x; b.u[1] = x.y; b.u[2] = x.z; b.u[3] = x.w; x = *(const v4u*)(A2T + wo); w.u[0] = x.x; w.u[1] = x.y; w.u[2] = x.z; w.u[3] = x.w; al0 = mma(w, b, al0);
                    x = *(const LAS v4u*)(lrow + 192 + 32 * ks); b.u[0] = x.x; b.u[1] = x.y; b.u[2] = x.z; b.u[3] = x.w; x = *(const v4u*)(A2T + 65536 + wo); w.u[0] = x.x; w.u[1] = x.y; w.u[2] = x.z; w.u[3] = x.w; al1 = mma(w, b, al1);
                }
#pragma unroll
                for (int ks = 0; ks < 5; ++ks) { Frag b, w; v4u x = *(const LAS v4u*)(lrow + 256 + 32 * ks); b.u[0] = x.x; b.u[1] = x.y; b.u[2] = x.z; b.u[3] = x.w;
                    x = *(const v4u*)(G2T + ((size_t)hd * 64 + 16 * nt + c) * 160 + 32 * ks + 8 * q); w.u[0] = x.x; w.u[1] = x.y; w.u[2] = x.z; w.u[3] = x.w; gl = mma(w, b, gl); }
                const int ch = hd * 64 + 16 * nt + 4 * q; const size_t o = (size_t)m * 1024 + ch;
                bf16* rw = RW + ((size_t)m * 16 + hd) * 576 + 16 * nt + 4 * q;
                const f32x4 kkw = *(const LAS f32x4*)(lpar + 3072 + ch), kaw = *(const LAS f32x4*)(lpar + 4096 + ch), rkw = *(const LAS f32x4*)(lpar + 5120 + ch);
                const f32x4 w00 = *(const LAS f32x4*)(lpar + 6144 + ch), w01 = *(const LAS f32x4*)(lpar + 7168 + ch), a00 = *(const LAS f32x4*)(lpar + 8192 + ch), a01 = *(const LAS f32x4*)(lpar + 9216 + ch);
                float kk[4], lw0[4], lw1[4], kd0[4], kd1[4], b0[4], b1[4];
#pragma unroll
                for (int n = 0; n < 4; ++n) { const float kx = k_[nt][n];
                    kk[n] = kx * kkw[n] * kn;
                    const float ic0 = sigmoidf_(a00[n] + al0[n]), ic1 = sigmoidf_(a01[n] + al1[n]);
                    lw0[n] = -0.6065306597f * 1.4426950409f * sigmoidf_(w00[n] + wl0[n]); lw1[n] = -0.6065306597f * 1.4426950409f * sigmoidf_(w01[n] + wl1[n]);
                    kd0[n] = kx * (1.0f + (ic0 - 1.0f) * kaw[n]); kd1[n] = kx * (1.0f + (ic1 - 1.0f) * kaw[n]); b0[n] = kk[n] * ic0; b1[n] = kk[n] * ic1;
                    bon0 += r_[nt][n] * kd0[n] * rkw[n]; bon1 += r_[nt][n] * kd1[n] * rkw[n]; }
                *(v2u*)(rw) = (v2u){cvtpk(r_[nt][0], r_[nt][1]), cvtpk(r_[nt][2], r_[nt][3])}; *(v2u*)(rw + 128) = (v2u){cvtpk(v_[nt][0], v_[nt][1]), cvtpk(v_[nt][2], v_[nt][3])};
                *(v2u*)(rw + 64) = (v2u){cvtpk(-kk[0], -kk[1]), cvtpk(-kk[2], -kk[3])};
                *(v2u*)(rw + 192) = (v2u){cvtpk(kd0[0], kd0[1]), cvtpk(kd0[2], kd0[3])}; *(v2u*)(rw + 256) = (v2u){cvtpk(kd1[0], kd1[1]), cvtpk(kd1[2], kd1[3])};
                *(v2u*)(rw + 320) = (v2u){cvtpk(b0[0], b0[1]), cvtpk(b0[2], b0[3])}; *(v2u*)(rw + 384) = (v2u){cvtpk(b1[0], b1[1]), cvtpk(b1[2], b1[3])};
                *(v2u*)(rw + 448) = (v2u){cvtpk(lw0[0], lw0[1]), cvtpk(lw0[2], lw0[3])}; *(v2u*)(rw + 512) = (v2u){cvtpk(lw1[0], lw1[1]), cvtpk(lw1[2], lw1[3])};
                *(f32x4*)(GT + o) = gl;
                __builtin_amdgcn_sched_barrier(0);
            }
            bon0 += __shfl_xor(bon0, 16); bon0 += __shfl_xor(bon0, 32); bon1 += __shfl_xor(bon1, 16); bon1 += __shfl_xor(bon1, 32);
            if (q == 0) { BON[((size_t)m * 2 + 0) * 16 + hd] = bon0; BON[((size_t)m * 2 + 1) * 16 + hd] = bon1; }
        }
#pragma unroll 1
        for (int r3 = 0; r3 < 3; ++r3) {
            const int unit = wave + 8 * r3; const int hd = unit / 3, mt = unit - hd * 3; const int m = m0 + 16 * mt + c; bool samp; int T, t; tok_info(m, samp, T, t);
            const bool hp = t > 0, hn = t + 1 < T;
            float sqk[2] = {0.f, 0.f};
#pragma unroll
            for (int pass = 0; pass < 2; ++pass) {
                float scl[2] = {1.f, 1.f};
                if (pass == 1) { sqk[0] += __shfl_xor(sqk[0], 16); sqk[0] += __shfl_xor(sqk[0], 32); sqk[1] += __shfl_xor(sqk[1], 16); sqk[1] += __shfl_xor(sqk[1], 32);
                    scl[0] = 1.0f / sqrtf(sqk[0] + 1e-6f); scl[1] = 1.0f / sqrtf(sqk[1] + 1e-6f); }
#pragma unroll
                for (int part = 0; part < 3; ++part) {
                    if (pass == 0 && part == 2) continue;
                    bf16* dst = GD + ((size_t)m * 8 + hd) * 384 + part * 128 + 4 * q; const float sc = part < 2 ? scl[part] : 1.f; float acc = 0.f;
#pragma unroll 4
                    for (int g = 0; g < 8; ++g) { const int ch = part * 1024 + hd * 128 + 16 * g + 4 * q; const bf16* pp = P + (size_t)m * PW + PC_GDN + ch;
                        const v2u x1 = *(const v2u*)pp; v2u x0 = {0u, 0u}, x2 = {0u, 0u}; if (hp) x0 = *(const v2u*)(pp - PW); if (hn) x2 = *(const v2u*)(pp + PW);
                        const f32x4 c0 = *(const LAS f32x4*)(lcw + ch), c1 = *(const LAS f32x4*)(lcw + 3072 + ch), c2 = *(const LAS f32x4*)(lcw + 2 * 3072 + ch);
                        float val[4];
                        val[0] = siluf_(bflo(x0.x) * c0[0] + bflo(x1.x) * c1[0] + bflo(x2.x) * c2[0]); val[1] = siluf_(bfhi(x0.x) * c0[1] + bfhi(x1.x) * c1[1] + bfhi(x2.x) * c2[1]);
                        val[2] = siluf_(bflo(x0.y) * c0[2] + bflo(x1.y) * c1[2] + bflo(x2.y) * c2[2]); val[3] = siluf_(bfhi(x0.y) * c0[3] + bfhi(x1.y) * c1[3] + bfhi(x2.y) * c2[3]);
                        if (pass == 0) acc += (val[0] * val[0] + val[1] * val[1]) + (val[2] * val[2] + val[3] * val[3]);
                        else *(v2u*)(dst + 16 * g) = (v2u){cvtpk(val[0] * sc, val[1] * sc), cvtpk(val[2] * sc, val[3] * sc)}; }
                    if (pass == 0) sqk[part] = acc;
                }
            }
        }
        for (int idx = tid; idx < 48 * 16; idx += NTHR) { const int tt = idx >> 4, dh = idx & 15; const int m = m0 + tt;
            BETA[(size_t)m * 16 + dh] = sigmoidf_(bf2f(P[(size_t)m * PW + PC_BETA + dh]));
            GG[(size_t)m * 16 + dh] = -1.4426950409f * __expf(a.in[I_ALOG][i * 16 + dh]) * softplusf_(bf2f(P[(size_t)m * PW + PC_ALPHA + dh]) + a.in[I_DTB][i * 16 + dh]); }
        __syncthreads();
    }
}
__device__ __forceinline__ void ph_post(const Args& a, int i) {
    const int tid = opaque_tid(), lane = tid & 63, wave = __builtin_amdgcn_readfirstlane(tid >> 6);
    const int gw = blockIdx.x * NWAVES + wave, NGW = gridDim.x * NWAVES;
    constexpr size_t S1 = (size_t)NTOK * 1024;
    const float* GT = (const float*)((const bf16*)(a.ws + WS_SC) + 12 * S1); const bf16* YS = (const bf16*)(a.ws + WS_Y); const bf16* OG = YS + 2 * S1;
    const bf16* P = (const bf16*)(a.ws + WS_P); bf16* O = (bf16*)(a.ws + WS_O);
    const float* gnw = a.in[I_GNW] + i * 128;
    for (int m = gw; m < NTOK; m += NGW) {
#pragma unroll
        for (int j = 0; j < 2; ++j) { const int ch = j * 512 + lane * 8; const size_t o = (size_t)m * 1024 + ch;
            const v4u y0 = *(const v4u*)(YS + o), y1 = *(const v4u*)(YS + S1 + o); const f32x4 g0 = *(const f32x4*)(GT + o), g1 = *(const f32x4*)(GT + o + 4);
            v4u w; w.x = pk2((bflo(y0.x) + bflo(y1.x)) * g0.x, (bfhi(y0.x) + bfhi(y1.x)) * g0.y); w.y = pk2((bflo(y0.y) + bflo(y1.y)) * g0.z, (bfhi(y0.y) + bfhi(y1.y)) * g0.w);
            w.z = pk2((bflo(y0.z) + bflo(y1.z)) * g1.x, (bfhi(y0.z) + bfhi(y1.z)) * g1.y); w.w = pk2((bflo(y0.w) + bflo(y1.w)) * g1.z, (bfhi(y0.w) + bfhi(y1.w)) * g1.w);
            *(v4u*)(O + (size_t)m * D + ch) = w; }
#pragma unroll
        for (int j = 0; j < 2; ++j) { const int ch = j * 512 + lane * 8; const size_t o = (size_t)m * 1024 + ch;
            const v4u o0 = *(const v4u*)(OG + o), o1 = *(const v4u*)(OG + S1 + o), zz = *(const v4u*)(P + (size_t)m * PW + PC_Z + ch);
            const f32x4 w0 = *(const f32x4*)(gnw + (ch & 127)), w1 = *(const f32x4*)(gnw + (ch & 127) + 4);
            float ov[8] = {bflo(o0.x) + bflo(o1.x), bfhi(o0.x) + bfhi(o1.x), bflo(o0.y) + bflo(o1.y), bfhi(o0.y) + bfhi(o1.y), bflo(o0.z) + bflo(o1.z), bfhi(o0.z) + bfhi(o1.z), bflo(o0.w) + bflo(o1.w), bfhi(o0.w) + bfhi(o1.w)};
            const float zv[8] = {bflo(zz.x), bfhi(zz.x), bflo(zz.y), bfhi(zz.y), bflo(zz.z), bfhi(zz.z), bflo(zz.w), bfhi(zz.w)};
            const float gw8[8] = {w0.x, w0.y, w0.z, w0.w, w1.x, w1.y, w1.z, w1.w};
            float ss = 0.f;
#pragma unroll
            for (int e = 0; e < 8; ++e) ss += ov[e] * ov[e];
            const float rs = 1.0f / sqrtf(row_sum16(ss) * (1.0f / 128.0f) + RMS_EPS);
#pragma unroll
            for (int e = 0; e < 8; ++e) ov[e] = ov[e] * rs * gw8[e] * siluf_(zv[e]);
            v4u w; w.x = pk2(ov[0], ov[1]); w.y = pk2(ov[2], ov[3]); w.z = pk2(ov[4], ov[5]); w.w = pk2(ov[6], ov[7]);
            *(v4u*)(O + (size_t)m * D + 1024 + ch) = w; }
    }
}

constexpr int PH_PER_LAYER = 9, N_PHASES = 2 + 4 * PH_PER_LAYER;
__host__ __device__ inline bool phase_exists(int ph) { if (ph == 0 || ph == N_PHASES - 1) return true; const int l = (ph - 1) / PH_PER_LAYER, k = (ph - 1) % PH_PER_LAYER; return (l & 1) ? !(k == 2 || k == 3 || k == 4) : true; }

#define RUN(ph) (a.ph_lo <= (ph) && (ph) < a.ph_hi)
#define SEAM(ph) do { if ((ph) + 1 < a.ph_hi) xcd_barrier(bar); } while (0)
#define SEAMX(ph) xcd_barrier(bar)
template <int L> __device__ __forceinline__ void run_layer(const Args& a, LAS unsigned char* lds, const XcdBarrier& bar) {
    constexpr int l = L, pb = 1 + PH_PER_LAYER * L, i = L >> 1;
    const int G = gridDim.x, bx = blockIdx.x;
    bf16* H = (bf16*)(a.ws + WS_H); bf16* O = (bf16*)(a.ws + WS_O); bf16* P = (bf16*)(a.ws + WS_P);
    const float* modl = (const float*)(a.ws + WS_MOD) + (size_t)l * 9 * 12288;
    if (RUN(pb + 0)) { ph_norm(a, l, 0); SEAM(pb + 0); }
#ifdef DUP_NORM
    if (RUN(pb + 0)) { ph_norm(a, l, 0); SEAMX(pb + 0); }
#endif
    if constexpr ((L & 1) == 0) {
        if (RUN(pb + 1)) { pg8::Gemm g{H, (const bf16*)(a.ws + WS_WIN) + (size_t)i * PW * 2048, NTOK, PW, 2048, 2048, 2048, 0, 0}; pg8::StaticOrder S; S.init(NTOK, PW, G, bx);
            pg8::EpiBf16 E{P, PW}; pg8::gemm_phase<pg8::EpiBf16, pg8::StaticOrder, true, true>(lds, g, S, E); SEAM(pb + 1); }
#ifdef DUP_GIN
        if (RUN(pb + 1)) { pg8::Gemm g{H, (const bf16*)(a.ws + WS_WIN) + (size_t)i * PW * 2048, NTOK, PW, 2048, 2048, 2048, 0, 0}; pg8::StaticOrder S; S.init(NTOK, PW, G, bx);
            pg8::EpiBf16 E{P, PW}; pg8::gemm_phase<pg8::EpiBf16, pg8::StaticOrder, true, true>(lds, g, S, E); SEAMX(pb + 1); }
#endif
        if (RUN(pb + 2)) { ph_prep(a, lds, i); SEAM(pb + 2); }
#ifdef DUP_PREP
        if (RUN(pb + 2)) { ph_prep(a, lds, i); SEAMX(pb + 2); }
#endif
        if (RUN(pb + 3)) { ph_scan(a, lds, i); SEAM(pb + 3); }
#ifdef DUP_SCAN
        if (RUN(pb + 3)) { ph_scan(a, lds, i); SEAMX(pb + 3); }
#endif
        if (RUN(pb + 4)) { ph_post(a, i); SEAM(pb + 4); }
#ifdef DUP_POST
        if (RUN(pb + 4)) { ph_post(a, i); SEAMX(pb + 4); }
#endif
        if (RUN(pb + 5)) { pg8::Gemm g{O, (const bf16*)(a.ws + WS_WOUT) + (size_t)i * 2048 * 2048, NTOK, 2048, 2048, 2048, 2048, 0, 0}; pg8::StaticOrder S; S.init(NTOK, 2048, G, bx);
            pg8::EpiResid E{l == 0 ? a.in[I_XP] : nullptr, a.in[I_XS], a.out, modl + 2 * 2048, nullptr};
            pg8::gemm_phase<pg8::EpiResid, pg8::StaticOrder, true, true>(lds, g, S, E); SEAM(pb + 5); }
    } else {
        if (RUN(pb + 1)) { ph_pool(a); SEAM(pb + 1); }
#ifdef DUP_POOL
        if (RUN(pb + 1)) { ph_pool(a); SEAMX(pb + 1); }
#endif
        if (RUN(pb + 5)) { pg8::Gemm g{O, (const bf16*)(a.ws + WS_WPOOL) + (size_t)i * 2048 * 512, NTOK, 2048, 512, 2048, 512, 1, 512}; pg8::StaticOrder S; S.init(NTOK, 2048, G, bx);
            pg8::EpiResid E{nullptr, nullptr, a.out, modl + 2 * 2048, a.in[I_POOLS] + i * 2048};
            pg8::gemm_phase<pg8::EpiResid, pg8::StaticOrder, true, true>(lds, g, S, E); SEAM(pb + 5); }
    }
    if (RUN(pb + 6)) { ph_norm(a, l, 1); SEAM(pb + 6); }
    if (RUN(pb + 7)) { pg8::Gemm g{H, (const bf16*)(a.ws + WS_WGU) + (size_t)l * 11264 * 2048, NTOK, 11264, 2048, 2048, 2048, 0, 0}; pg8::StaticOrder S; S.init(NTOK, 11264, G, bx);
        pg8::EpiSwiGLU E{P, DFF}; pg8::gemm_phase<pg8::EpiSwiGLU, pg8::StaticOrder, true, true>(lds, g, S, E); SEAM(pb + 7); }
#ifdef DUP_GGU
    if (RUN(pb + 7)) { pg8::Gemm g{H, (const bf16*)(a.ws + WS_WGU) + (size_t)l * 11264 * 2048, NTOK, 11264, 2048, 2048, 2048, 0, 0}; pg8::StaticOrder S; S.init(NTOK, 11264, G, bx);
        pg8::EpiSwiGLU E{P, DFF}; pg8::gemm_phase<pg8::EpiSwiGLU, pg8::StaticOrder, true, true>(lds, g, S, E); SEAMX(pb + 7); }
#endif
    if (RUN(pb + 8)) { pg8::Gemm g{P, (const bf16*)(a.ws + WS_WDN) + (size_t)l * 2048 * DFF, NTOK, 2048, DFF, DFF, DFF, 0, 0}; pg8::StaticOrder S; S.init(NTOK, 2048, G, bx);
        pg8::EpiResid E{nullptr, nullptr, a.out, modl + 5 * 2048, nullptr};
        pg8::gemm_phase<pg8::EpiResid, pg8::StaticOrder, true, true>(lds, g, S, E); SEAM(pb + 8); }
}

__global__ void __launch_bounds__(NTHR, 2) fwd(Args a) {
    extern __shared__ __attribute__((aligned(16))) unsigned char lds_raw[];
    LAS unsigned char* lds = (LAS unsigned char*)lds_raw;
    const int tid = threadIdx.x;
    volatile LAS unsigned* MISC = (volatile LAS unsigned*)(lds + LDS_MISC);
    for (int u = tid; u < (LDS_BYTES - LDS_STAGE) / 4; u += NTHR) ((LAS unsigned*)(lds + LDS_STAGE))[u] = 0u;
    __syncthreads();
    XcdBarrier bar; bar.bar = (unsigned*)(a.ws + WS_CTL) + CW_BAR; bar.x = 0; bar.st = nullptr;
    const bool multi = a.ph_hi - a.ph_lo > 1;
    if (multi) bar = xcd_barrier_post((unsigned*)(a.ws + WS_CTL) + CW_BAR, MISC + 8);
    if (RUN(0)) { ph_pre(a, lds); SEAM(0); }
#ifdef DUP_PRE
    if (RUN(0)) { ph_pre(a, lds); SEAMX(0); }
#endif
    run_layer<0>(a, lds, bar);
    run_layer<1>(a, lds, bar);
    run_layer<2>(a, lds, bar);
    run_layer<3>(a, lds, bar);
    if (RUN(N_PHASES - 1)) ph_final(a);
}
#undef RUN
#undef SEAM
#undef SEAMX

#ifndef MK_ONE_LAUNCH
#define MK_ONE_LAUNCH 1
#endif
extern "C" void kernel_launch(void* const* d_in, const int* in_sizes, int n_in, void* d_out, int out_size, void* d_ws, size_t ws_size, hipStream_t stream) {
    static int grid = 0;
    if (grid == 0) {
        if (n_in != N_IN || ws_size < WS_END) { fprintf(stderr, "kernel_launch: expected %d inputs and >= %zu bytes of workspace; got %d, %zu\n", (int)N_IN, (size_t)WS_END, n_in, ws_size); grid = -1; return; }
        int dev = 0, cus = 0, per_cu = 0;
        if (hipGetDevice(&dev) != hipSuccess || hipDeviceGetAttribute(&cus, hipDeviceAttributeMultiprocessorCount, dev) != hipSuccess) { grid = -1; return; }
        if (hipFuncSetAttribute((const void*)fwd, hipFuncAttributeMaxDynamicSharedMemorySize, LDS_BYTES) != hipSuccess) { fprintf(stderr, "kernel_launch: hipFuncSetAttribute failed\n"); grid = -1; return; }
        if (hipOccupancyMaxActiveBlocksPerMultiprocessor(&per_cu, (const void*)fwd, NTHR, LDS_BYTES) != hipSuccess || per_cu < 1) fprintf(stderr, "kernel_launch: occupancy query reports %d\n", per_cu);
        (void)hipGetLastError();
        grid = cus;
    }
    if (grid < 0) return;
    if (hipMemsetAsync((char*)d_ws + WS_CTL, 0, CTL_ZERO_BYTES, stream) != hipSuccess) return;
    Args a{};
    for (int i = 0; i < N_IN; ++i) a.in[i] = (const float*)d_in[i];
    a.out = (float*)d_out; a.ws = (unsigned char*)d_ws;
#if MK_ONE_LAUNCH
    a.ph_lo = 0; a.ph_hi = N_PHASES;
    hipLaunchKernelGGL(fwd, dim3(grid), dim3(NTHR), LDS_BYTES, stream, a);
#else
    for (int ph = 0; ph < N_PHASES; ++ph) { if (!phase_exists(ph)) continue; a.ph_lo = ph; a.ph_hi = ph + 1; hipLaunchKernelGGL(fwd, dim3(grid), dim3(NTHR), LDS_BYTES, stream, a); }
#endif
}
```

Measured before the change: 6.489 ms.

## Tile scan workspace buffers into 16-token blocks and prefetch next chunk in RWKV scan

Rewrites the RW, GD, GT, YS and O intermediate layouts into 16-token by 16-lane tiles so that prep writes, scan reads/writes and the post phase access contiguous 256-element blocks instead of strided rows. The RWKV scan now prefetches the next chunk's inputs during the current chunk's compute, and keeps the projected V fragments in LDS (per-wave scratch grows) to relieve register pressure. It also swaps exp/div/sqrt for hardware exp2/rcp/rsq intrinsics and makes neighbour loads unconditional with selects. The cost is more LDS per wave and slightly lower transcendental accuracy.

```diff
diff --git a/kernel.hip b/kernel.hip
--- a/kernel.hip
+++ b/kernel.hip
@@ -251,8 +251,8 @@
 __device__ __forceinline__ float bf2f(bf16 b) { return __builtin_bit_cast(float, (unsigned)b << 16); }
 __device__ __forceinline__ float bflo(unsigned w) { return __builtin_bit_cast(float, w << 16); }
 __device__ __forceinline__ float bfhi(unsigned w) { return __builtin_bit_cast(float, w & 0xffff0000u); }
-__device__ __forceinline__ float sigmoidf_(float x) { return 1.0f / (1.0f + __expf(-x)); }
-__device__ __forceinline__ float siluf_(float x) { return x / (1.0f + __expf(-x)); }
+__device__ __forceinline__ float sigmoidf_(float x) { return __builtin_amdgcn_rcpf(1.0f + __builtin_amdgcn_exp2f(-1.4426950409f * x)); }
+__device__ __forceinline__ float siluf_(float x) { return x * __builtin_amdgcn_rcpf(1.0f + __builtin_amdgcn_exp2f(-1.4426950409f * x)); }
 __device__ __forceinline__ float softplusf_(float x) { return x > 20.f ? x : log1pf(__expf(x)); }
 __device__ __forceinline__ float wave_sum(float v) {
 #pragma unroll
@@ -515,12 +515,12 @@
 #pragma unroll
     for (int n = 0; n < 4; ++n) { mlt[n] = (4 * q + n) < c; mle[n] = (4 * q + n) <= c; eye[n] = (4 * q + n) == c ? 1.f : 0.f; }
     const int nch = T >> 4;
-    const int kof = (3 + d) * 64, bof = (5 + d) * 64, lof = (7 + d) * 64;
+    const int kof = (3 + d) * 1024, bof = (5 + d) * 1024, lof = (7 + d) * 1024;
     v2u nr[4], na[4], nk[4], nb[4], nlw[4], nv[4];
+    { const int tok = d ? T - 1 - c : c; const int mrow = row0 + tok; const bf16* rw = RW + (((size_t)(mrow >> 4) * 16 + h) * 9) * 1024 + (mrow & 15) * 16 + 4 * q;
+#pragma unroll
+        for (int g = 0; g < 4; ++g) { nr[g] = *(const v2u*)(rw + 256 * g); na[g] = *(const v2u*)(rw + 1024 + 256 * g); nk[g] = *(const v2u*)(rw + kof + 256 * g); nb[g] = *(const v2u*)(rw + bof + 256 * g); nlw[g] = *(const v2u*)(rw + lof + 256 * g); nv[g] = *(const v2u*)(rw + 2048 + 256 * g); } }
     for (int ch = 0; ch < nch; ++ch) {
-        { const int tok = d ? T - 1 - (16 * ch + c) : 16 * ch + c; const bf16* rw = RW + ((size_t)(row0 + tok) * 16 + h) * 576 + 4 * q;
-#pragma unroll
-            for (int g = 0; g < 4; ++g) { nr[g] = *(const v2u*)(rw + 16 * g); na[g] = *(const v2u*)(rw + 64 + 16 * g); nk[g] = *(const v2u*)(rw + kof + 16 * g); nb[g] = *(const v2u*)(rw + bof + 16 * g); nlw[g] = *(const v2u*)(rw + lof + 16 * g); nv[g] = *(const v2u*)(rw + 128 + 16 * g); } }
         Frag f_at[2], f_rt[2], f_bt[2], f_kt[2], f_bh[2], f_kh[2], f_v[2];
 #pragma unroll
         for (int g = 0; g < 4; ++g) {
@@ -541,9 +541,9 @@
             f_v[ks].u[2 * hf] = nv[g].x; f_v[ks].u[2 * hf + 1] = nv[g].y;
             __builtin_amdgcn_sched_barrier(0);
         }
-        v2u pV[4]; LAS v4u* sBK = (LAS v4u*)(wscr + 1024);
-#pragma unroll
-        for (int g = 0; g < 4; ++g) { const f32x4 dv = mma(f_v[g >> 1], sel[g & 1], F4Z); pV[g].x = cvtpk(dv.x, dv.y); pV[g].y = cvtpk(dv.z, dv.w);
+        LAS v2u* sV = (LAS v2u*)(wscr + 3072); LAS v4u* sBK = (LAS v4u*)(wscr + 1024);
+#pragma unroll
+        for (int g = 0; g < 4; ++g) { const f32x4 dv = mma(f_v[g >> 1], sel[g & 1], F4Z); sV[g * 64 + lane] = (v2u){cvtpk(dv.x, dv.y), cvtpk(dv.z, dv.w)};
             const Frag fb = feed2(mma(f_bh[g >> 1], sel[g & 1], F4Z), mma(f_kh[g >> 1], sel[g & 1], F4Z)); sBK[g * 64 + lane] = (v4u){fb.u[0], fb.u[1], fb.u[2], fb.u[3]}; }
         __builtin_amdgcn_sched_barrier(0);
         f32x4 dLab = mma(f_at[1], f_bt[1], mma(f_at[0], f_bt[0], F4Z));
@@ -555,11 +555,15 @@
         for (int n = 0; n < 4; ++n) { dLab[n] = (c < 4 * q + n) ? dLab[n] : 0.f; dLabT[n] = mlt[n] ? dLabT[n] : 0.f; dLakT[n] = mlt[n] ? dLakT[n] : 0.f; dArbT[n] = mle[n] ? dArbT[n] : 0.f; dArkT[n] = mle[n] ? dArkT[n] : 0.f; }
         const Frag fTT = feed1(tri_inv_T(dLab, dLabT, eye)), fLakT = feed1(dLakT), fArbT = feed1(dArbT), fArkT = feed1(dArkT);
         __builtin_amdgcn_sched_barrier(0);
+        { const int chn = ch + 1 < nch ? ch + 1 : ch; const int tok = d ? T - 1 - (16 * chn + c) : 16 * chn + c; const int mrow = row0 + tok; const bf16* rw = RW + (((size_t)(mrow >> 4) * 16 + h) * 9) * 1024 + (mrow & 15) * 16 + 4 * q;
+#pragma unroll
+            for (int g = 0; g < 4; ++g) { nr[g] = *(const v2u*)(rw + 256 * g); na[g] = *(const v2u*)(rw + 1024 + 256 * g); nk[g] = *(const v2u*)(rw + kof + 256 * g); nb[g] = *(const v2u*)(rw + bof + 256 * g); nlw[g] = *(const v2u*)(rw + lof + 256 * g); nv[g] = *(const v2u*)(rw + 2048 + 256 * g); } }
+        __builtin_amdgcn_sched_barrier(0);
         v2u pSA[4];
         const int tokbase = 16 * ch + 4 * q;
 #pragma unroll
         for (int vt = 0; vt < 4; ++vt) {
-            const Frag fS0 = feed2(S[0][vt], S[1][vt]), fS1 = feed2(S[2][vt], S[3][vt]); Frag fV; fV.u[0] = pV[vt].x; fV.u[1] = pV[vt].y; fV.u[2] = 0u; fV.u[3] = 0u;
+            const Frag fS0 = feed2(S[0][vt], S[1][vt]), fS1 = feed2(S[2][vt], S[3][vt]); const v2u pv = sV[vt * 64 + lane]; Frag fV; fV.u[0] = pv.x; fV.u[1] = pv.y; fV.u[2] = 0u; fV.u[3] = 0u;
             f32x4 rhs = mma(f_at[1], fS1, mma(f_at[0], fS0, F4Z)); rhs = mma(fLakT, fV, rhs);
             const f32x4 sa = mma(fTT, feed1(rhs), F4Z); pSA[vt].x = cvtpk(sa.x, sa.y); pSA[vt].y = cvtpk(sa.z, sa.w);
             Frag fSA; fSA.u[0] = pSA[vt].x; fSA.u[1] = pSA[vt].y; fSA.u[2] = 0u; fSA.u[3] = 0u;
@@ -569,7 +573,7 @@
             __builtin_amdgcn_sched_barrier(0);
         }
 #pragma unroll
-        for (int vt = 0; vt < 4; ++vt) { Frag fB; fB.u[0] = pSA[vt].x; fB.u[1] = pSA[vt].y; fB.u[2] = pV[vt].x; fB.u[3] = pV[vt].y;
+        for (int vt = 0; vt < 4; ++vt) { const v2u pv = sV[vt * 64 + lane]; Frag fB; fB.u[0] = pSA[vt].x; fB.u[1] = pSA[vt].y; fB.u[2] = pv.x; fB.u[3] = pv.y;
 #pragma unroll
             for (int kt = 0; kt < 4; ++kt) { f32x4 cin;
 #pragma unroll
@@ -586,13 +590,13 @@
             float mean[4], rs[4], bon[4]; size_t orow[4];
 #pragma unroll
             for (int n = 0; n < 4; ++n) { const float m1 = row_sum16(s1[n]) * (1.0f / 64.0f), m2 = row_sum16(s2[n]) * (1.0f / 64.0f); mean[n] = m1; rs[n] = 1.0f / sqrtf(fmaxf(m2 - m1 * m1, 0.f) + GN_EPS);
-                const int t = tokbase + n; const int tok = d ? T - 1 - t : t; orow[n] = (size_t)(row0 + tok); bon[n] = BON[(orow[n] * 2 + d) * 16 + h]; }
+                const int t = tokbase + n; const int tok = d ? T - 1 - t : t; const int mrow = row0 + tok; bon[n] = BON[((size_t)mrow * 2 + d) * 16 + h]; orow[n] = (((size_t)(mrow >> 4) * 16 + h) * 4) * 256 + (mrow & 15) * 16 + c; }
 #pragma unroll
             for (int vt = 0; vt < 4; ++vt) { const float lw_ = lnw[16 * vt + c], lb_ = lnb[16 * vt + c];
-                const float vv[4] = {bflo(pV[vt].x), bfhi(pV[vt].x), bflo(pV[vt].y), bfhi(pV[vt].y)};
+                const v2u pv = sV[vt * 64 + lane]; const float vv[4] = {bflo(pv.x), bfhi(pv.x), bflo(pv.y), bfhi(pv.y)};
 #pragma unroll
                 for (int n = 0; n < 4; ++n) { const float yv = wscr[2048 + (vt * 4 + n) * 64 + lane];
-                    YS[orow[n] * 1024 + h * 64 + 16 * vt + c] = (bf16)f2bf((yv - mean[n]) * rs[n] * lw_ + lb_ + bon[n] * vv[n]); } }
+                    YS[orow[n] + vt * 256] = (bf16)f2bf((yv - mean[n]) * rs[n] * lw_ + lb_ + bon[n] * vv[n]); } }
         }
     }
     if (s < 16) { float* so = a.out + OUT_SRW + ((((size_t)s * 2 + i) * 2 + d) * 16 + h) * 4096;
@@ -635,11 +639,11 @@
     for (int n = 0; n < 4; ++n) eye[n] = (4 * q + n) == c ? 1.f : 0.f;
     const int nch = T >> 4;
     Frag nk[4], nq[4], nv; float nbeta, ng;
-    { const int tok = d ? T - 1 - c : c; const size_t row = row0 + tok; const bf16* gd = GD + (row * 8 + h) * 384 + 4 * q;
-#pragma unroll
-        for (int ks = 0; ks < 4; ++ks) { const v2u k0 = *(const v2u*)(gd + 128 + 32 * ks), k1 = *(const v2u*)(gd + 128 + 32 * ks + 16), q0 = *(const v2u*)(gd + 32 * ks), q1 = *(const v2u*)(gd + 32 * ks + 16);
+    { const int tok = d ? T - 1 - c : c; const size_t row = row0 + tok; const bf16* gd = GD + ((((row >> 4) * 8 + h) * 3) * 8) * 256 + (row & 15) * 16 + 4 * q;
+#pragma unroll
+        for (int ks = 0; ks < 4; ++ks) { const v2u k0 = *(const v2u*)(gd + 2048 + 512 * ks), k1 = *(const v2u*)(gd + 2048 + 512 * ks + 256), q0 = *(const v2u*)(gd + 512 * ks), q1 = *(const v2u*)(gd + 512 * ks + 256);
             nk[ks].u[0] = k0.x; nk[ks].u[1] = k0.y; nk[ks].u[2] = k1.x; nk[ks].u[3] = k1.y; nq[ks].u[0] = q0.x; nq[ks].u[1] = q0.y; nq[ks].u[2] = q1.x; nq[ks].u[3] = q1.y; }
-        { const v2u v0 = *(const v2u*)(gd + 256 + 32 * vb), v1 = *(const v2u*)(gd + 256 + 32 * vb + 16); nv.u[0] = v0.x; nv.u[1] = v0.y; nv.u[2] = v1.x; nv.u[3] = v1.y; }
+        { const v2u v0 = *(const v2u*)(gd + 4096 + 512 * vb), v1 = *(const v2u*)(gd + 4096 + 512 * vb + 256); nv.u[0] = v0.x; nv.u[1] = v0.y; nv.u[2] = v1.x; nv.u[3] = v1.y; }
         nbeta = BETA[row * 16 + d * 8 + h]; ng = GG[row * 16 + d * 8 + h]; }
     for (int ch = 0; ch < nch; ++ch) {
         const float beta = nbeta, gl = ng;
@@ -679,16 +683,16 @@
             const Frag fVn = feed1(mma(fTT, feed1(rhs), F4Z));
             o = mma(fAtT, fVn, o);
 #pragma unroll
-            for (int n = 0; n < 4; ++n) { const int t = tokbase + n; const int tok = d ? T - 1 - t : t; O[(size_t)(row0 + tok) * 1024 + h * 128 + 32 * vb + 16 * vt + c] = (bf16)f2bf(o[n]); }
+            for (int n = 0; n < 4; ++n) { const int t = tokbase + n; const int tok = d ? T - 1 - t : t; const int mrow = row0 + tok; O[(((size_t)(mrow >> 4) * 8 + h) * 8 + 2 * vb + vt) * 256 + (mrow & 15) * 16 + c] = (bf16)f2bf(o[n]); }
 #pragma unroll
             for (int kt = 0; kt < 8; ++kt) { const v2u w = sKd[kt * 64 + lane]; Frag fK; fK.u[0] = w.x; fK.u[1] = w.y; fK.u[2] = 0u; fK.u[3] = 0u; S[kt][vt] = mma(fK, fVn, S[kt][vt] * eGC); }
         }
         asm volatile("" ::: "memory");
-        { const int chn = ch + 1 < nch ? ch + 1 : ch; const int tok = d ? T - 1 - (16 * chn + c) : 16 * chn + c; const size_t row = row0 + tok; const bf16* gd = GD + (row * 8 + h) * 384 + 4 * q;
-#pragma unroll
-            for (int ks = 0; ks < 4; ++ks) { const v2u k0 = *(const v2u*)(gd + 128 + 32 * ks), k1 = *(const v2u*)(gd + 128 + 32 * ks + 16), q0 = *(const v2u*)(gd + 32 * ks), q1 = *(const v2u*)(gd + 32 * ks + 16);
+        { const int chn = ch + 1 < nch ? ch + 1 : ch; const int tok = d ? T - 1 - (16 * chn + c) : 16 * chn + c; const size_t row = row0 + tok; const bf16* gd = GD + ((((row >> 4) * 8 + h) * 3) * 8) * 256 + (row & 15) * 16 + 4 * q;
+#pragma unroll
+            for (int ks = 0; ks < 4; ++ks) { const v2u k0 = *(const v2u*)(gd + 2048 + 512 * ks), k1 = *(const v2u*)(gd + 2048 + 512 * ks + 256), q0 = *(const v2u*)(gd + 512 * ks), q1 = *(const v2u*)(gd + 512 * ks + 256);
                 nk[ks].u[0] = k0.x; nk[ks].u[1] = k0.y; nk[ks].u[2] = k1.x; nk[ks].u[3] = k1.y; nq[ks].u[0] = q0.x; nq[ks].u[1] = q0.y; nq[ks].u[2] = q1.x; nq[ks].u[3] = q1.y; }
-            { const v2u v0 = *(const v2u*)(gd + 256 + 32 * vb), v1 = *(const v2u*)(gd + 256 + 32 * vb + 16); nv.u[0] = v0.x; nv.u[1] = v0.y; nv.u[2] = v1.x; nv.u[3] = v1.y; }
+            { const v2u v0 = *(const v2u*)(gd + 4096 + 512 * vb), v1 = *(const v2u*)(gd + 4096 + 512 * vb + 256); nv.u[0] = v0.x; nv.u[1] = v0.y; nv.u[2] = v1.x; nv.u[3] = v1.y; }
             nbeta = BETA[row * 16 + d * 8 + h]; ng = GG[row * 16 + d * 8 + h]; }
     }
     if (s < 16) { float* so = a.out + OUT_SDL + ((((size_t)s * 2 + i) * 2 + d) * 8 + h) * 16384 + 32 * vb + c;
@@ -701,7 +705,7 @@
 }
 __device__ __forceinline__ void ph_scan(const Args& a, LAS unsigned char* lds, int i) {
     const int tid = opaque_tid(), lane = tid & 63, wave = __builtin_amdgcn_readfirstlane(tid >> 6);
-    LAS float* wscr = (LAS float*)(lds + wave * 12288);
+    LAS float* wscr = (LAS float*)(lds + wave * 14336);
     const int G = gridDim.x;
     for (int task = wave * G + blockIdx.x; task < 2304; task += NWAVES * G) {
         if (task >= 256 && task < 512) { const int t = task - 256; rwkv_task(a, i, 16 + (t >> 5), (t & 31) >> 1, t & 1, lane, wscr); }
@@ -741,24 +745,31 @@
     __syncthreads();
     for (int tile = blockIdx.x; tile < NTOK / 48; tile += gridDim.x) {
         const int m0 = tile * 48;
+#ifdef PREP_DUP_A
+        for (int rep = 0; rep < 2; ++rep)
+#endif
         for (int it = 0; it < 10; ++it) {
             float xv[4], xsv[4]; int jjv[4], ttv[4];
 #pragma unroll
             for (int u = 0; u < 4; ++u) { const int idx = tid + NTHR * (4 * it + u); const bool ok = idx < 48 * 416; const int tt = ok ? idx / 416 : 0, jj = ok ? idx - tt * 416 : 0; jjv[u] = ok ? jj : -1; ttv[u] = tt;
                 const int m = m0 + tt; bool samp; int T, t; tok_info(m, samp, T, t); int dt; bool valid; shift_nb(samp, T, t, jj & 3, dt, valid);
-                xv[u] = bf2f(P[(size_t)m * PW + PC_LORA + jj]); xsv[u] = valid ? bf2f(P[(size_t)(m + dt) * PW + PC_LORA + jj]) : 0.f; }
+                xv[u] = bf2f(P[(size_t)m * PW + PC_LORA + jj]); const float ls = bf2f(P[(size_t)(m + (valid ? dt : 0)) * PW + PC_LORA + jj]); xsv[u] = valid ? ls : 0.f; }
 #pragma unroll
             for (int u = 0; u < 4; ++u) { const int jj = jjv[u]; if (jj >= 0) { float v = xv[u] + (xsv[u] - xv[u]) * MU[3072 + jj];
-                if (jj < 128) { const float e = __expf(2.0f * v); v = 1.0f - 2.0f / (e + 1.0f); } else if (jj >= 256) v = sigmoidf_(v);
+                if (jj < 128) { const float e = __builtin_amdgcn_exp2f(2.8853900818f * v); v = 1.0f - 2.0f * __builtin_amdgcn_rcpf(e + 1.0f); } else if (jj >= 256) v = sigmoidf_(v);
                 la[ttv[u] * LA_LD + jj] = (bf16)f2bf(v); } }
         }
         __syncthreads();
+#ifdef PREP_DUP_RW
+#pragma unroll 1
+        for (int rep = 0; rep < 2; ++rep)
+#endif
 #pragma unroll 1
         for (int u = 0; u < 6; ++u) {
             const int hd = wave * 2 + u / 3, mt = u % 3; const int m = m0 + 16 * mt + c; bool samp; int T, t; tok_info(m, samp, T, t);
             int dtn[4]; bool vn[4];
 #pragma unroll
-            for (int n = 0; n < 4; ++n) shift_nb(samp, T, t, n, dtn[n], vn[n]);
+            for (int n = 0; n < 4; ++n) { shift_nb(samp, T, t, n, dtn[n], vn[n]); dtn[n] = vn[n] ? dtn[n] : 0; }
             float r_[4][4], k_[4][4], v_[4][4]; float ss = 0.f;
 #pragma unroll
             for (int nt = 0; nt < 4; ++nt) { const int ch = hd * 64 + 16 * nt + 4 * q; const bf16* pr = P + (size_t)m * PW + ch;
@@ -767,11 +778,11 @@
                 const float xr[4] = {bflo(wr.x), bfhi(wr.x), bflo(wr.y), bfhi(wr.y)}, xk[4] = {bflo(wk.x), bfhi(wk.x), bflo(wk.y), bfhi(wk.y)}, xv[4] = {bflo(wv.x), bfhi(wv.x), bflo(wv.y), bfhi(wv.y)};
 #pragma unroll
                 for (int n = 0; n < 4; ++n) { const bf16* pn = pr + (long)dtn[n] * PW + n;
-                    const float nr = vn[n] ? bf2f(pn[0]) : 0.f, nk = vn[n] ? bf2f(pn[1024]) : 0.f, nv = vn[n] ? bf2f(pn[2048]) : 0.f;
+                    const float lr = bf2f(pn[0]), lk = bf2f(pn[1024]), lv = bf2f(pn[2048]); const float nr = vn[n] ? lr : 0.f, nk = vn[n] ? lk : 0.f, nv = vn[n] ? lv : 0.f;
                     r_[nt][n] = xr[n] + (nr - xr[n]) * mur[n]; k_[nt][n] = xk[n] + (nk - xk[n]) * muk[n]; v_[nt][n] = xv[n] + (nv - xv[n]) * muv[n];
                     const float kkr = k_[nt][n] * kkw[n]; ss += kkr * kkr; } }
             ss += __shfl_xor(ss, 16); ss += __shfl_xor(ss, 32);
-            const float kn = 1.0f / sqrtf(ss + 1e-12f);
+            const float kn = __builtin_amdgcn_rsqf(ss + 1e-12f);
             float bon0 = 0.f, bon1 = 0.f;
             const LAS bf16* lrow = la + (16 * mt + c) * LA_LD + 8 * q;
 #pragma unroll
@@ -790,7 +801,7 @@
                 for (int ks = 0; ks < 5; ++ks) { Frag b, w; v4u x = *(const LAS v4u*)(lrow + 256 + 32 * ks); b.u[0] = x.x; b.u[1] = x.y; b.u[2] = x.z; b.u[3] = x.w;
                     x = *(const v4u*)(G2T + ((size_t)hd * 64 + 16 * nt + c) * 160 + 32 * ks + 8 * q); w.u[0] = x.x; w.u[1] = x.y; w.u[2] = x.z; w.u[3] = x.w; gl = mma(w, b, gl); }
                 const int ch = hd * 64 + 16 * nt + 4 * q; const size_t o = (size_t)m * 1024 + ch;
-                bf16* rw = RW + ((size_t)m * 16 + hd) * 576 + 16 * nt + 4 * q;
+                bf16* rw = RW + ((((size_t)(m >> 4) * 16 + hd) * 9) * 4 + nt) * 256 + c * 16 + 4 * q;
                 const f32x4 kkw = *(const LAS f32x4*)(lpar + 3072 + ch), kaw = *(const LAS f32x4*)(lpar + 4096 + ch), rkw = *(const LAS f32x4*)(lpar + 5120 + ch);
                 const f32x4 w00 = *(const LAS f32x4*)(lpar + 6144 + ch), w01 = *(const LAS f32x4*)(lpar + 7168 + ch), a00 = *(const LAS f32x4*)(lpar + 8192 + ch), a01 = *(const LAS f32x4*)(lpar + 9216 + ch);
                 float kk[4], lw0[4], lw1[4], kd0[4], kd1[4], b0[4], b1[4];
@@ -801,17 +812,21 @@
                     lw0[n] = -0.6065306597f * 1.4426950409f * sigmoidf_(w00[n] + wl0[n]); lw1[n] = -0.6065306597f * 1.4426950409f * sigmoidf_(w01[n] + wl1[n]);
                     kd0[n] = kx * (1.0f + (ic0 - 1.0f) * kaw[n]); kd1[n] = kx * (1.0f + (ic1 - 1.0f) * kaw[n]); b0[n] = kk[n] * ic0; b1[n] = kk[n] * ic1;
                     bon0 += r_[nt][n] * kd0[n] * rkw[n]; bon1 += r_[nt][n] * kd1[n] * rkw[n]; }
-                *(v2u*)(rw) = (v2u){cvtpk(r_[nt][0], r_[nt][1]), cvtpk(r_[nt][2], r_[nt][3])}; *(v2u*)(rw + 128) = (v2u){cvtpk(v_[nt][0], v_[nt][1]), cvtpk(v_[nt][2], v_[nt][3])};
-                *(v2u*)(rw + 64) = (v2u){cvtpk(-kk[0], -kk[1]), cvtpk(-kk[2], -kk[3])};
-                *(v2u*)(rw + 192) = (v2u){cvtpk(kd0[0], kd0[1]), cvtpk(kd0[2], kd0[3])}; *(v2u*)(rw + 256) = (v2u){cvtpk(kd1[0], kd1[1]), cvtpk(kd1[2], kd1[3])};
-                *(v2u*)(rw + 320) = (v2u){cvtpk(b0[0], b0[1]), cvtpk(b0[2], b0[3])}; *(v2u*)(rw + 384) = (v2u){cvtpk(b1[0], b1[1]), cvtpk(b1[2], b1[3])};
-                *(v2u*)(rw + 448) = (v2u){cvtpk(lw0[0], lw0[1]), cvtpk(lw0[2], lw0[3])}; *(v2u*)(rw + 512) = (v2u){cvtpk(lw1[0], lw1[1]), cvtpk(lw1[2], lw1[3])};
-                *(f32x4*)(GT + o) = gl;
+                *(v2u*)(rw) = (v2u){cvtpk(r_[nt][0], r_[nt][1]), cvtpk(r_[nt][2], r_[nt][3])}; *(v2u*)(rw + 2 * 1024) = (v2u){cvtpk(v_[nt][0], v_[nt][1]), cvtpk(v_[nt][2], v_[nt][3])};
+                *(v2u*)(rw + 1 * 1024) = (v2u){cvtpk(-kk[0], -kk[1]), cvtpk(-kk[2], -kk[3])};
+                *(v2u*)(rw + 3 * 1024) = (v2u){cvtpk(kd0[0], kd0[1]), cvtpk(kd0[2], kd0[3])}; *(v2u*)(rw + 4 * 1024) = (v2u){cvtpk(kd1[0], kd1[1]), cvtpk(kd1[2], kd1[3])};
+                *(v2u*)(rw + 5 * 1024) = (v2u){cvtpk(b0[0], b0[1]), cvtpk(b0[2], b0[3])}; *(v2u*)(rw + 6 * 1024) = (v2u){cvtpk(b1[0], b1[1]), cvtpk(b1[2], b1[3])};
+                *(v2u*)(rw + 7 * 1024) = (v2u){cvtpk(lw0[0], lw0[1]), cvtpk(lw0[2], lw0[3])}; *(v2u*)(rw + 8 * 1024) = (v2u){cvtpk(lw1[0], lw1[1]), cvtpk(lw1[2], lw1[3])};
+                *(f32x4*)(GT + (((size_t)(m >> 4) * 16 + hd) * 4 + nt) * 256 + c * 16 + 4 * q) = gl;
                 __builtin_amdgcn_sched_barrier(0);
             }
             bon0 += __shfl_xor(bon0, 16); bon0 += __shfl_xor(bon0, 32); bon1 += __shfl_xor(bon1, 16); bon1 += __shfl_xor(bon1, 32);
             if (q == 0) { BON[((size_t)m * 2 + 0) * 16 + hd] = bon0; BON[((size_t)m * 2 + 1) * 16 + hd] = bon1; }
         }
+#ifdef PREP_DUP_GD
+#pragma unroll 1
+        for (int rep = 0; rep < 2; ++rep)
+#endif
 #pragma unroll 1
         for (int r3 = 0; r3 < 3; ++r3) {
             const int unit = wave + 8 * r3; const int hd = unit / 3, mt = unit - hd * 3; const int m = m0 + 16 * mt + c; bool samp; int T, t; tok_info(m, samp, T, t);
@@ -821,20 +836,21 @@
             for (int pass = 0; pass < 2; ++pass) {
                 float scl[2] = {1.f, 1.f};
                 if (pass == 1) { sqk[0] += __shfl_xor(sqk[0], 16); sqk[0] += __shfl_xor(sqk[0], 32); sqk[1] += __shfl_xor(sqk[1], 16); sqk[1] += __shfl_xor(sqk[1], 32);
-                    scl[0] = 1.0f / sqrtf(sqk[0] + 1e-6f); scl[1] = 1.0f / sqrtf(sqk[1] + 1e-6f); }
+                    scl[0] = __builtin_amdgcn_rsqf(sqk[0] + 1e-6f); scl[1] = __builtin_amdgcn_rsqf(sqk[1] + 1e-6f); }
 #pragma unroll
                 for (int part = 0; part < 3; ++part) {
                     if (pass == 0 && part == 2) continue;
-                    bf16* dst = GD + ((size_t)m * 8 + hd) * 384 + part * 128 + 4 * q; const float sc = part < 2 ? scl[part] : 1.f; float acc = 0.f;
+                    bf16* dst = GD + ((((size_t)(m >> 4) * 8 + hd) * 3 + part) * 8) * 256 + c * 16 + 4 * q;
+                    const float sc = part < 2 ? scl[part] : 1.f; float acc = 0.f;
 #pragma unroll 4
                     for (int g = 0; g < 8; ++g) { const int ch = part * 1024 + hd * 128 + 16 * g + 4 * q; const bf16* pp = P + (size_t)m * PW + PC_GDN + ch;
-                        const v2u x1 = *(const v2u*)pp; v2u x0 = {0u, 0u}, x2 = {0u, 0u}; if (hp) x0 = *(const v2u*)(pp - PW); if (hn) x2 = *(const v2u*)(pp + PW);
+                        const v2u x1 = *(const v2u*)pp; v2u x0 = *(const v2u*)(pp - (hp ? PW : 0)), x2 = *(const v2u*)(pp + (hn ? PW : 0)); x0.x = hp ? x0.x : 0u; x0.y = hp ? x0.y : 0u; x2.x = hn ? x2.x : 0u; x2.y = hn ? x2.y : 0u;
                         const f32x4 c0 = *(const LAS f32x4*)(lcw + ch), c1 = *(const LAS f32x4*)(lcw + 3072 + ch), c2 = *(const LAS f32x4*)(lcw + 2 * 3072 + ch);
                         float val[4];
                         val[0] = siluf_(bflo(x0.x) * c0[0] + bflo(x1.x) * c1[0] + bflo(x2.x) * c2[0]); val[1] = siluf_(bfhi(x0.x) * c0[1] + bfhi(x1.x) * c1[1] + bfhi(x2.x) * c2[1]);
                         val[2] = siluf_(bflo(x0.y) * c0[2] + bflo(x1.y) * c1[2] + bflo(x2.y) * c2[2]); val[3] = siluf_(bfhi(x0.y) * c0[3] + bfhi(x1.y) * c1[3] + bfhi(x2.y) * c2[3]);
                         if (pass == 0) acc += (val[0] * val[0] + val[1] * val[1]) + (val[2] * val[2] + val[3] * val[3]);
-                        else *(v2u*)(dst + 16 * g) = (v2u){cvtpk(val[0] * sc, val[1] * sc), cvtpk(val[2] * sc, val[3] * sc)}; }
+                        else *(v2u*)(dst + 256 * g) = (v2u){cvtpk(val[0] * sc, val[1] * sc), cvtpk(val[2] * sc, val[3] * sc)}; }
                     if (pass == 0) sqk[part] = acc;
                 }
             }
@@ -847,33 +863,30 @@
 }
 __device__ __forceinline__ void ph_post(const Args& a, int i) {
     const int tid = opaque_tid(), lane = tid & 63, wave = __builtin_amdgcn_readfirstlane(tid >> 6);
-    const int gw = blockIdx.x * NWAVES + wave, NGW = gridDim.x * NWAVES;
+    const int gw = blockIdx.x * NWAVES + wave, NGW = gridDim.x * NWAVES; const int c = lane & 15, q = lane >> 4;
     constexpr size_t S1 = (size_t)NTOK * 1024;
     const float* GT = (const float*)((const bf16*)(a.ws + WS_SC) + 12 * S1); const bf16* YS = (const bf16*)(a.ws + WS_Y); const bf16* OG = YS + 2 * S1;
     const bf16* P = (const bf16*)(a.ws + WS_P); bf16* O = (bf16*)(a.ws + WS_O);
     const float* gnw = a.in[I_GNW] + i * 128;
-    for (int m = gw; m < NTOK; m += NGW) {
-#pragma unroll
-        for (int j = 0; j < 2; ++j) { const int ch = j * 512 + lane * 8; const size_t o = (size_t)m * 1024 + ch;
-            const v4u y0 = *(const v4u*)(YS + o), y1 = *(const v4u*)(YS + S1 + o); const f32x4 g0 = *(const f32x4*)(GT + o), g1 = *(const f32x4*)(GT + o + 4);
-            v4u w; w.x = pk2((bflo(y0.x) + bflo(y1.x)) * g0.x, (bfhi(y0.x) + bfhi(y1.x)) * g0.y); w.y = pk2((bflo(y0.y) + bflo(y1.y)) * g0.z, (bfhi(y0.y) + bfhi(y1.y)) * g0.w);
-            w.z = pk2((bflo(y0.z) + bflo(y1.z)) * g1.x, (bfhi(y0.z) + bfhi(y1.z)) * g1.y); w.w = pk2((bflo(y0.w) + bflo(y1.w)) * g1.z, (bfhi(y0.w) + bfhi(y1.w)) * g1.w);
-            *(v4u*)(O + (size_t)m * D + ch) = w; }
-#pragma unroll
-        for (int j = 0; j < 2; ++j) { const int ch = j * 512 + lane * 8; const size_t o = (size_t)m * 1024 + ch;
-            const v4u o0 = *(const v4u*)(OG + o), o1 = *(const v4u*)(OG + S1 + o), zz = *(const v4u*)(P + (size_t)m * PW + PC_Z + ch);
-            const f32x4 w0 = *(const f32x4*)(gnw + (ch & 127)), w1 = *(const f32x4*)(gnw + (ch & 127) + 4);
-            float ov[8] = {bflo(o0.x) + bflo(o1.x), bfhi(o0.x) + bfhi(o1.x), bflo(o0.y) + bflo(o1.y), bfhi(o0.y) + bfhi(o1.y), bflo(o0.z) + bflo(o1.z), bfhi(o0.z) + bfhi(o1.z), bflo(o0.w) + bflo(o1.w), bfhi(o0.w) + bfhi(o1.w)};
-            const float zv[8] = {bflo(zz.x), bfhi(zz.x), bflo(zz.y), bfhi(zz.y), bflo(zz.z), bfhi(zz.z), bflo(zz.w), bfhi(zz.w)};
-            const float gw8[8] = {w0.x, w0.y, w0.z, w0.w, w1.x, w1.y, w1.z, w1.w};
-            float ss = 0.f;
-#pragma unroll
-            for (int e = 0; e < 8; ++e) ss += ov[e] * ov[e];
-            const float rs = 1.0f / sqrtf(row_sum16(ss) * (1.0f / 128.0f) + RMS_EPS);
-#pragma unroll
-            for (int e = 0; e < 8; ++e) ov[e] = ov[e] * rs * gw8[e] * siluf_(zv[e]);
-            v4u w; w.x = pk2(ov[0], ov[1]); w.y = pk2(ov[2], ov[3]); w.z = pk2(ov[4], ov[5]); w.w = pk2(ov[6], ov[7]);
-            *(v4u*)(O + (size_t)m * D + 1024 + ch) = w; }
+    for (int u = gw; u < (NTOK / 16) * 24; u += NGW) {
+        const int tb = u / 24, hh = u - tb * 24; const int m = tb * 16 + c;
+        if (hh < 16) { const size_t blk = (((size_t)tb * 16 + hh) * 4) * 256 + c * 16 + 4 * q;
+#pragma unroll
+            for (int g = 0; g < 4; ++g) { const v2u y0 = *(const v2u*)(YS + blk + 256 * g), y1 = *(const v2u*)(YS + S1 + blk + 256 * g); const f32x4 gt = *(const f32x4*)(GT + blk + 256 * g);
+                v2u w; w.x = pk2((bflo(y0.x) + bflo(y1.x)) * gt.x, (bfhi(y0.x) + bfhi(y1.x)) * gt.y); w.y = pk2((bflo(y0.y) + bflo(y1.y)) * gt.z, (bfhi(y0.y) + bfhi(y1.y)) * gt.w);
+                *(v2u*)(O + (size_t)m * D + hh * 64 + 16 * g + 4 * q) = w; } }
+        else { const int h = hh - 16; const size_t blk = (((size_t)tb * 8 + h) * 8) * 256 + c * 16 + 4 * q;
+            float ov[8][4]; float ss = 0.f;
+#pragma unroll
+            for (int g = 0; g < 8; ++g) { const v2u o0 = *(const v2u*)(OG + blk + 256 * g), o1 = *(const v2u*)(OG + S1 + blk + 256 * g);
+                ov[g][0] = bflo(o0.x) + bflo(o1.x); ov[g][1] = bfhi(o0.x) + bfhi(o1.x); ov[g][2] = bflo(o0.y) + bflo(o1.y); ov[g][3] = bfhi(o0.y) + bfhi(o1.y);
+                ss += (ov[g][0] * ov[g][0] + ov[g][1] * ov[g][1]) + (ov[g][2] * ov[g][2] + ov[g][3] * ov[g][3]); }
+            ss += __shfl_xor(ss, 16); ss += __shfl_xor(ss, 32);
+            const float rs = __builtin_amdgcn_rsqf(ss * (1.0f / 128.0f) + RMS_EPS);
+#pragma unroll
+            for (int g = 0; g < 8; ++g) { const int ch = 16 * g + 4 * q; const v2u zz = *(const v2u*)(P + (size_t)m * PW + PC_Z + h * 128 + ch); const f32x4 gwv = *(const f32x4*)(gnw + ch);
+                v2u w; w.x = pk2(ov[g][0] * rs * gwv.x * siluf_(bflo(zz.x)), ov[g][1] * rs * gwv.y * siluf_(bfhi(zz.x))); w.y = pk2(ov[g][2] * rs * gwv.z * siluf_(bflo(zz.y)), ov[g][3] * rs * gwv.w * siluf_(bfhi(zz.y)));
+                *(v2u*)(O + (size_t)m * D + 1024 + h * 128 + ch) = w; } }
     }
 }
 
```

Result: faster. 6.152 ms (-5.2%).
